# Kernel tuning notes

Hardware: AMD Instinct MI355X
Metric: run time of the kernel (lower is better)

The kernel has to match this reference:

```python
"""Two layers of a parallel-branch hybrid decoder trunk (Griffin-style gated merge).

Per layer (pre-RMSNorm, plain residual adds):
  h = RMSNorm(x)
  one combined input projection of h whose columns are partitioned into
    [MLA q-compression | MLA kv-compression + decoupled rope key |
     SWA-GQA q | SWA-GQA k | SWA-GQA v | memory cross-attn q | 3 branch gates]
  branch A: multi-head latent attention (DeepSeek-V3), causal, decoupled rotary key
  branch B: sliding-window (128) GQA with learned per-head sinks (gpt-oss), banded
            blocks, T5 relative-position bias (table shared by both layers)
  branch C: cross-attention (4 heads) into 256 memory tokens
  y = sum_b sigmoid(gate_b(h)) * (o_b @ W_o_b);  x += y @ W_out
  x += SquaredReLU-MLP(RMSNorm(x))
Final RMSNorm.

Inputs: x (BATCH, SEQ, D_MODEL) f32, mem (BATCH, 256, D_MODEL) f32, parameters.
Output: (BATCH, SEQ, D_MODEL).
"""
import math
import jax, jax.numpy as jnp
from jax import lax

D_MODEL = 1024
BATCH = 1
SEQ = 16384
DEPTH = 2

MLA_HEADS = 8
MLA_Q_LORA = 256
MLA_KV_LORA = 128
MLA_NOPE = 64
MLA_ROPE = 32
MLA_V = 64
Q_BLOCK = 128
ROPE_THETA = 10000.0
SWA_HEADS = 8
SWA_KV_HEADS = 2
SWA_HD = 64
WINDOW = 128
BLOCK = 128
REL_BUCKETS = 32
REL_MAX_DIST = 128
MEM_LEN = 256
MEM_HEADS = 4
MEM_HD = 128
N_BRANCH = 3
D_FF = 4 * D_MODEL
EPS = 1e-6

IN_SIZES = (
    MLA_Q_LORA,
    MLA_KV_LORA + MLA_ROPE,
    SWA_HEADS * SWA_HD,
    SWA_KV_HEADS * SWA_HD,
    SWA_KV_HEADS * SWA_HD,
    MEM_HEADS * MEM_HD,
    N_BRANCH * D_MODEL,
)
IN_COLS = sum(IN_SIZES)


def rms_norm(x, g):
    x32 = x.astype(jnp.float32)
    y = x32 * lax.rsqrt(jnp.mean(x32 * x32, axis=-1, keepdims=True) + EPS)
    return y.astype(x.dtype) * g


def split_points():
    pts, acc = [], 0
    for s in IN_SIZES[:-1]:
        acc += s
        pts.append(acc)
    return pts


def rope_tables(seq):
    pos = jnp.arange(seq, dtype=jnp.float32)
    inv = 1.0 / (ROPE_THETA ** (jnp.arange(0, MLA_ROPE, 2, dtype=jnp.float32) / MLA_ROPE))
    ang = pos[:, None] * inv[None, :]
    return jnp.cos(ang), jnp.sin(ang)


def apply_rope(t, cos, sin):
    cos = cos.astype(t.dtype)
    sin = sin.astype(t.dtype)
    t1, t2 = jnp.split(t, 2, axis=-1)
    return jnp.concatenate([t1 * cos - t2 * sin, t2 * cos + t1 * sin], axis=-1)


def t5_bucket(dist):
    """Causal (unidirectional) T5 bucket of non-negative distance q-k."""
    n = jnp.maximum(dist, 0)
    max_exact = REL_BUCKETS // 2
    nf = jnp.maximum(n, 1).astype(jnp.float32)
    large = max_exact + (jnp.log(nf / max_exact) / math.log(REL_MAX_DIST / max_exact)
                         * (REL_BUCKETS - max_exact)).astype(jnp.int32)
    large = jnp.minimum(large, REL_BUCKETS - 1)
    return jnp.where(n < max_exact, n, large)


def mla_attention(q_nope, q_rope, k_nope, k_rope, v):
    """Causal MLA over 128-query blocks.
    q_nope (B,S,H,NOPE), q_rope (B,S,H,ROPE), k_nope (B,S,H,NOPE), k_rope (B,S,ROPE) shared,
    v (B,S,H,V) -> (B,S,H*V)."""
    B, S = q_nope.shape[0], q_nope.shape[1]
    nb = S // Q_BLOCK
    scale = (MLA_NOPE + MLA_ROPE) ** -0.5
    k_pos = jnp.arange(S)

    def to_blocks(t):
        return jnp.moveaxis(t.reshape(B, nb, Q_BLOCK, *t.shape[2:]), 1, 0)

    def one_block(args):
        qn, qr, i = args
        s = (jnp.einsum('bqhd,bkhd->bhqk', qn, k_nope)
             + jnp.einsum('bqhd,bkd->bhqk', qr, k_rope)).astype(jnp.float32) * scale
        q_pos = i * Q_BLOCK + jnp.arange(Q_BLOCK)
        s = jnp.where(k_pos[None, :] <= q_pos[:, None], s, -jnp.inf)
        p = jax.nn.softmax(s, axis=-1).astype(v.dtype)
        return jnp.einsum('bhqk,bkhd->bqhd', p, v)

    out = lax.map(one_block, (to_blocks(q_nope), to_blocks(q_rope), jnp.arange(nb)))
    return jnp.moveaxis(out, 0, 1).reshape(B, S, MLA_HEADS * MLA_V)


def swa_attention(q, k, v, rel_bias, sinks):
    """Sliding-window GQA with T5 bias and per-head sink logits, banded blocks.
    q (B,S,SWA_HEADS,HD), k/v (B,S,SWA_KV_HEADS,HD), rel_bias (BUCKETS,SWA_HEADS),
    sinks (SWA_HEADS,) -> (B,S,SWA_HEADS*HD)."""
    B, S = q.shape[0], q.shape[1]
    nb = S // BLOCK
    G, R = SWA_KV_HEADS, SWA_HEADS // SWA_KV_HEADS
    qb = q.reshape(B, nb, BLOCK, G, R, SWA_HD)
    kb = k.reshape(B, nb, BLOCK, G, SWA_HD)
    vb = v.reshape(B, nb, BLOCK, G, SWA_HD)

    def with_prev(t):
        prev = jnp.pad(t, ((0, 0), (1, 0), (0, 0), (0, 0), (0, 0)))[:, :-1]
        return jnp.concatenate([prev, t], axis=2)

    kk, vv = with_prev(kb), with_prev(vb)
    s = jnp.einsum('bnqgrd,bnkgd->bngrqk', qb, kk).astype(jnp.float32) * (SWA_HD ** -0.5)

    qi = jnp.arange(BLOCK)[:, None]
    kj = jnp.arange(2 * BLOCK)[None, :]
    dist = qi + BLOCK - kj
    bias = rel_bias.astype(jnp.float32)[t5_bucket(dist)]
    bias = jnp.transpose(bias, (2, 0, 1)).reshape(G, R, BLOCK, 2 * BLOCK)
    band = (dist >= 0) & (dist < WINDOW)
    has_prev = (jnp.arange(nb) > 0)[:, None, None] | (kj >= BLOCK)[None]
    valid = band[None] & has_prev
    s = jnp.where(valid[None, :, None, None], s + bias, -jnp.inf)

    sink = jnp.broadcast_to(sinks.astype(jnp.float32).reshape(1, 1, G, R, 1, 1),
                            s.shape[:-1] + (1,))
    p = jax.nn.softmax(jnp.concatenate([s, sink], axis=-1), axis=-1)[..., :-1].astype(v.dtype)
    o = jnp.einsum('bngrqk,bnkgd->bnqgrd', p, vv)
    return o.reshape(B, S, SWA_HEADS * SWA_HD)


def mem_attention(q, km, vm):
    """Cross-attention into memory tokens. q (B,S,Hm,Dm), km/vm (B,M,Hm,Dm) -> (B,S,Hm*Dm)."""
    B, S = q.shape[0], q.shape[1]
    s = jnp.einsum('bshd,bmhd->bhsm', q, km).astype(jnp.float32) * (MEM_HD ** -0.5)
    p = jax.nn.softmax(s, axis=-1).astype(vm.dtype)
    return jnp.einsum('bhsm,bmhd->bshd', p, vm).reshape(B, S, MEM_HEADS * MEM_HD)


def setup_inputs(seed: int = 0) -> dict:
    key = jax.random.key(seed)
    ks = jax.random.split(key, 24)

    def nrm(k, shape, scale):
        return jax.random.normal(k, shape, jnp.float32) * scale

    def gain(k, shape):
        return 1.0 + 0.02 * jax.random.normal(k, shape, jnp.float32)

    L, D = DEPTH, D_MODEL
    return {
        "x": nrm(ks[0], (BATCH, SEQ, D), 1.0),
        "mem": nrm(ks[1], (BATCH, MEM_LEN, D), 1.0),
        "rel_bias": nrm(ks[2], (REL_BUCKETS, SWA_HEADS), 0.5),
        "attn_norm": gain(ks[3], (L, D)),
        "mem_norm": gain(ks[4], (L, D)),
        "w_in": nrm(ks[5], (L, D, IN_COLS), D ** -0.5),
        "b_gate": nrm(ks[6], (L, N_BRANCH * D), 0.02),
        "mla_q_norm": gain(ks[7], (L, MLA_Q_LORA)),
        "w_uq": nrm(ks[8], (L, MLA_Q_LORA, MLA_HEADS * (MLA_NOPE + MLA_ROPE)), MLA_Q_LORA ** -0.5),
        "mla_kv_norm": gain(ks[9], (L, MLA_KV_LORA)),
        "w_ukv": nrm(ks[10], (L, MLA_KV_LORA, MLA_HEADS * (MLA_NOPE + MLA_V)), MLA_KV_LORA ** -0.5),
        "attn_sinks": nrm(ks[11], (L, SWA_HEADS), 0.5),
        "w_mem_kv": nrm(ks[12], (L, D, 2 * MEM_HEADS * MEM_HD), D ** -0.5),
        "w_o_mla": nrm(ks[13], (L, MLA_HEADS * MLA_V, D), (MLA_HEADS * MLA_V) ** -0.5),
        "w_o_swa": nrm(ks[14], (L, SWA_HEADS * SWA_HD, D), (SWA_HEADS * SWA_HD) ** -0.5),
        "w_o_mem": nrm(ks[15], (L, MEM_HEADS * MEM_HD, D), (MEM_HEADS * MEM_HD) ** -0.5),
        "w_out": nrm(ks[16], (L, D, D), D ** -0.5),
        "mlp_norm": gain(ks[17], (L, D)),
        "w_up": nrm(ks[18], (L, D, D_FF), D ** -0.5),
        "w_down": nrm(ks[19], (L, D_FF, D), D_FF ** -0.5),
        "final_norm": gain(ks[20], (D,)),
    }


def reference(x, mem, rel_bias, attn_norm, mem_norm, w_in, b_gate, mla_q_norm, w_uq,
              mla_kv_norm, w_ukv, attn_sinks, w_mem_kv, w_o_mla, w_o_swa, w_o_mem,
              w_out, mlp_norm, w_up, w_down, final_norm):
    B, S, D = x.shape
    cos, sin = rope_tables(S)
    pts = split_points()

    for l in range(DEPTH):
        h = rms_norm(x, attn_norm[l])
        proj = h @ w_in[l]
        c_q, kv_a, q_s, k_s, v_s, q_m, gates = jnp.split(proj, pts, axis=-1)

        c_q = rms_norm(c_q, mla_q_norm[l])
        q = (c_q @ w_uq[l]).reshape(B, S, MLA_HEADS, MLA_NOPE + MLA_ROPE)
        q_nope = q[..., :MLA_NOPE]
        q_pe = apply_rope(q[..., MLA_NOPE:], cos[:, None, :], sin[:, None, :])
        c_kv = rms_norm(kv_a[..., :MLA_KV_LORA], mla_kv_norm[l])
        k_pe = apply_rope(kv_a[..., MLA_KV_LORA:], cos, sin)
        kv = (c_kv @ w_ukv[l]).reshape(B, S, MLA_HEADS, MLA_NOPE + MLA_V)
        o_mla = mla_attention(q_nope, q_pe, kv[..., :MLA_NOPE], k_pe, kv[..., MLA_NOPE:])

        o_swa = swa_attention(q_s.reshape(B, S, SWA_HEADS, SWA_HD),
                              k_s.reshape(B, S, SWA_KV_HEADS, SWA_HD),
                              v_s.reshape(B, S, SWA_KV_HEADS, SWA_HD),
                              rel_bias, attn_sinks[l])

        mn = rms_norm(mem, mem_norm[l])
        kvm = (mn @ w_mem_kv[l]).reshape(mem.shape[0], MEM_LEN, 2, MEM_HEADS, MEM_HD)
        o_mem = mem_attention(q_m.reshape(B, S, MEM_HEADS, MEM_HD), kvm[:, :, 0], kvm[:, :, 1])

        g = jax.nn.sigmoid(gates + b_gate[l]).reshape(B, S, N_BRANCH, D)
        y = (g[..., 0, :] * (o_mla @ w_o_mla[l])
             + g[..., 1, :] * (o_swa @ w_o_swa[l])
             + g[..., 2, :] * (o_mem @ w_o_mem[l]))
        x = x + y @ w_out[l]

        h = rms_norm(x, mlp_norm[l])
        x = x + jnp.square(jax.nn.relu(h @ w_up[l])) @ w_down[l]

    return rms_norm(x, final_norm)
```

## Files before the change

kernel.hip:

```cpp
#include <hip/hip_runtime.h>
#include <hip/hip_cooperative_groups.h>
#include <cstdio>
#include <cstdint>
namespace cg = cooperative_groups;
namespace pg8 {
#define PG8_LAS __attribute__((address_space(3)))
typedef unsigned short bf16_t;
typedef short bf16x8 __attribute__((ext_vector_type(8)));
typedef float f32x4 __attribute__((ext_vector_type(4)));
typedef unsigned u32x4 __attribute__((ext_vector_type(4)));
constexpr int BM = 256, BK = 64, HALF = 128, HTB = HALF * BK * 2  , STAGE_BYTES = 8 * HTB, NXCD = 8, WGM = 8;

__host__ __device__ __forceinline__ int lds_byte(int r, int c) { const int st = (r >> 4) * 2 + (c >> 5), rr = r & 15, cc = c & 31, ob = rr * 64 + cc * 2; return st * 1024 + (ob ^ (((ob >> 9) & 1) << 5)); }
__host__ __device__ __forceinline__ void stage_rc(int b, int& R, int& C) { const int st = b / 1024, sb = b % 1024, swz = sb ^ (((sb >> 9) & 1) << 5); R = (st >> 1) * 16 + swz / 64; C = (st & 1) * 32 + (swz % 64) / 2; }
__host__ __device__ __forceinline__ int perm32(int rho) { const int n = rho >> 4, i = rho & 15; return 8 * (i >> 2) + 4 * n + (i & 3); }

struct Unit { int pm, pn; };
struct Gemm { const bf16_t* A; const bf16_t* Bt; int M, N, K; };

struct StaticOrder {
    int nM, nN, nwg, G, c;
    __host__ __device__ void init(int M, int N, int G_, int c_) { nM = M / BM; nN = N / BM; nwg = nM * nN; G = G_; c = c_; }
    __host__ __device__ bool next(int i, Unit& u) const {
        const long L = (long)i * G + c; if (L >= nwg) return false;
        int wgid = (int)L; { const int q = nwg / NXCD, r = nwg % NXCD, xcd = wgid % NXCD, off = wgid / NXCD; wgid = (xcd < r ? xcd * (q + 1) : r * (q + 1) + (xcd - r) * q) + off; }
        const int nig = WGM * nN, gid = wgid / nig, fm = gid * WGM, gsz = (nM - fm) < WGM ? (nM - fm) : WGM;
        u.pm = fm + ((wgid % nig) % gsz); u.pn = (wgid % nig) / gsz; return true;
    }
    __device__ __forceinline__ void a_ready(const Unit&) const {}
    __device__ __forceinline__ void done(const Unit&) const {}
};

__device__ __forceinline__ unsigned cvt_pk_bf16(float lo, float hi) { unsigned r; asm volatile("v_cvt_pk_bf16_f32 %0, %1, %2" : "=v"(r) : "v"(lo), "v"(hi)); return r; }
typedef float f32x2 __attribute__((ext_vector_type(2)));
template <class Epi, class Sched, bool ALIGN_EPI = false, bool SP2 = false>
__device__ __forceinline__ void gemm_phase(PG8_LAS unsigned char* lds, const Gemm g, const Sched& S, const Epi& E) {
    int tid_o = threadIdx.x; asm volatile("" : "+v"(tid_o));
    const int tid = tid_o, wid = __builtin_amdgcn_readfirstlane(tid >> 6), lane = tid & 63, wr = wid >> 2, wc = wid & 3, fr = lane & 15, fq = lane >> 4;
    const int K = g.K, nt = K / BK;
    unsigned voffA[2], voffB[2];
#pragma unroll
    for (int i = 0; i < 2; ++i) { int R, C; stage_rc(tid * 16 + i * 8192, R, C); const int Rb = Epi::PERM ? ((R & ~31) + perm32(R & 31)) : R;
        voffA[i] = (unsigned)(R * K + C) * 2u; voffB[i] = (unsigned)(Rb * K + C) * 2u; }
    const size_t kstep = (size_t)(BK * 2);
    const size_t hstep = (size_t)HALF * K * 2;
    const size_t tstep = 2 * hstep;
    const unsigned ldsw = (unsigned)wid * 1024u;
    const int aoff = lds_byte(wr * 64 + fr, fq * 8), boff = lds_byte(wc * 32 + fr, fq * 8);
#define PG8_SA(b, h) (((b) * 2 + (h)) * HTB)
#define PG8_SB(b, h) ((4 + (b) * 2 + (h)) * HTB)
#define PG8_STAGE(bufoff, gbase, voff) do { _Pragma("unroll") for (int _i = 0; _i < 2; ++_i) \
        __builtin_amdgcn_global_load_lds((const unsigned*)((const char*)(gbase) + (voff)[_i]), (PG8_LAS unsigned*)(lds + (bufoff) + ldsw + _i * 8192), 16, 0, 0); } while (0)
#define PG8_LDA(dst, b, h) do { _Pragma("unroll") for (int m = 0; m < 4; ++m) _Pragma("unroll") for (int k = 0; k < 2; ++k) dst[m][k] = *(const PG8_LAS bf16x8*)(lds + PG8_SA(b, h) + aoff + m * 2048 + k * 1024); } while (0)
#define PG8_LDB(dst, b, h) do { _Pragma("unroll") for (int n = 0; n < 2; ++n) _Pragma("unroll") for (int k = 0; k < 2; ++k) dst[n][k] = *(const PG8_LAS bf16x8*)(lds + PG8_SB(b, h) + boff + n * 2048 + k * 1024); } while (0)
#define PG8_MMA(ai, bj, At, Bt) do { __builtin_amdgcn_s_setprio(1); _Pragma("unroll") for (int m = 0; m < 4; ++m) _Pragma("unroll") for (int n = 0; n < 2; ++n) _Pragma("unroll") for (int k = 0; k < 2; ++k) \
        acc[ai][bj][m][n] = __builtin_amdgcn_mfma_f32_16x16x32_bf16(Bt[n][k], At[m][k], acc[ai][bj][m][n], 0, 0, 0); __builtin_amdgcn_s_setprio(0); } while (0)
#define PG8_WAIT_V(n) asm volatile("s_waitcnt vmcnt(" #n ")" ::: "memory")
#define PG8_WAIT_L(n) asm volatile("s_waitcnt lgkmcnt(" #n ")" ::: "memory")
#define PG8_BAR __builtin_amdgcn_s_barrier()
#define PG8_SCHED __builtin_amdgcn_sched_barrier(0)
    Unit cur, nxt; int ui = 0;
    if (!S.next(0, cur)) return;
    f32x4 acc[2][2][4][2];
#pragma unroll
    for (int a = 0; a < 2; ++a)
#pragma unroll
        for (int b = 0; b < 2; ++b)
#pragma unroll
            for (int m = 0; m < 4; ++m)
#pragma unroll
                for (int n = 0; n < 2; ++n) acc[a][b][m][n] = (f32x4){0.f, 0.f, 0.f, 0.f};
    bf16x8 At[4][2], B0[2][2], B1[2][2];
    const char* cA = (const char*)g.A + (size_t)cur.pm * tstep; const char* cB = (const char*)g.Bt + (size_t)cur.pn * tstep;
    S.a_ready(cur);
    if constexpr (SP2) {
        PG8_STAGE(PG8_SB(0, 0), cB, voffB); PG8_STAGE(PG8_SB(0, 1), cB + hstep, voffB); PG8_STAGE(PG8_SA(0, 0), cA, voffA); PG8_STAGE(PG8_SA(0, 1), cA + hstep, voffA);
        if (wr == 1) PG8_BAR;
        PG8_WAIT_V(2); PG8_BAR;
        PG8_STAGE(PG8_SB(1, 0), cB + kstep, voffB); PG8_STAGE(PG8_SA(1, 0), cA + kstep, voffA); PG8_STAGE(PG8_SB(1, 1), cB + hstep + kstep, voffB);
        PG8_WAIT_V(6); PG8_BAR;
    } else {
        PG8_STAGE(PG8_SB(0, 0), cB, voffB); PG8_STAGE(PG8_SA(0, 0), cA, voffA); PG8_STAGE(PG8_SB(0, 1), cB + hstep, voffB); PG8_STAGE(PG8_SA(0, 1), cA + hstep, voffA);
        if (wr == 1) PG8_BAR;
        PG8_WAIT_V(4); PG8_BAR;
        PG8_STAGE(PG8_SB(1, 0), cB + kstep, voffB); PG8_STAGE(PG8_SA(1, 0), cA + kstep, voffA); PG8_STAGE(PG8_SB(1, 1), cB + hstep + kstep, voffB);
        PG8_WAIT_V(6); PG8_BAR;
    }
    for (;;) {
        const bool has_next = S.next(ui + 1, nxt);
        const char* nA = has_next ? (const char*)g.A + (size_t)nxt.pm * tstep : cA; const char* nB = has_next ? (const char*)g.Bt + (size_t)nxt.pn * tstep : cB;
        for (int t = 0; t < nt; t += 2) {
            const bool last = (t == nt - 2);
            const char* a1 = cA + (size_t)(t + 1) * kstep;
            const char* a2 = last ? nA : cA + (size_t)(t + 2) * kstep; const char* b2 = last ? nB : cB + (size_t)(t + 2) * kstep;
            const char* a3 = a2 + kstep; const char* b3 = b2 + kstep;
            if (last && has_next) S.a_ready(nxt);
            if constexpr (SP2) {
            PG8_LDB(B0, 0, 0); PG8_LDB(B1, 0, 1); PG8_SCHED; PG8_LDA(At, 0, 0); PG8_STAGE(PG8_SA(1, 1), a1 + hstep, voffA);
            PG8_WAIT_V(8); PG8_WAIT_L(0); PG8_BAR; PG8_MMA(0, 0, At, B0); PG8_MMA(0, 1, At, B1); PG8_BAR; PG8_SCHED;
            PG8_LDA(At, 0, 1); PG8_STAGE(PG8_SB(0, 0), b2, voffB); PG8_STAGE(PG8_SB(0, 1), b2 + hstep, voffB); PG8_STAGE(PG8_SA(0, 0), a2, voffA);
            PG8_WAIT_V(8); PG8_WAIT_L(0); PG8_BAR; PG8_MMA(1, 0, At, B0); PG8_MMA(1, 1, At, B1); PG8_BAR; PG8_SCHED;
            PG8_LDB(B0, 1, 0); PG8_LDB(B1, 1, 1); PG8_SCHED; PG8_LDA(At, 1, 0); PG8_STAGE(PG8_SA(0, 1), a2 + hstep, voffA);
            PG8_WAIT_V(8); PG8_WAIT_L(0); PG8_BAR; PG8_MMA(0, 0, At, B0); PG8_MMA(0, 1, At, B1); PG8_BAR; PG8_SCHED;
            PG8_LDA(At, 1, 1); PG8_STAGE(PG8_SB(1, 0), b3, voffB); PG8_STAGE(PG8_SB(1, 1), b3 + hstep, voffB); PG8_STAGE(PG8_SA(1, 0), a3, voffA);
            PG8_WAIT_V(8); PG8_WAIT_L(0); PG8_BAR; PG8_MMA(1, 0, At, B0); PG8_MMA(1, 1, At, B1); PG8_BAR; PG8_SCHED;
            } else {
            PG8_LDB(B0, 0, 0); PG8_SCHED; PG8_LDA(At, 0, 0); PG8_STAGE(PG8_SA(1, 1), a1 + hstep, voffA);
            PG8_WAIT_L(8); PG8_BAR; PG8_WAIT_L(0); PG8_MMA(0, 0, At, B0); PG8_BAR; PG8_SCHED;
            PG8_LDB(B1, 0, 1); PG8_STAGE(PG8_SB(0, 0), b2, voffB);
            PG8_BAR; PG8_WAIT_L(0); PG8_MMA(0, 1, At, B1); PG8_BAR;
            PG8_LDA(At, 0, 1); PG8_STAGE(PG8_SA(0, 0), a2, voffA);
            PG8_BAR; PG8_WAIT_L(0); PG8_MMA(1, 0, At, B0); PG8_BAR; PG8_SCHED;
            PG8_STAGE(PG8_SB(0, 1), b2 + hstep, voffB);
            PG8_WAIT_V(6); PG8_BAR; PG8_MMA(1, 1, At, B1); PG8_BAR;
            PG8_LDB(B0, 1, 0); PG8_SCHED; PG8_LDA(At, 1, 0); PG8_STAGE(PG8_SA(0, 1), a2 + hstep, voffA);
            PG8_WAIT_L(8); PG8_BAR; PG8_WAIT_L(0); PG8_MMA(0, 0, At, B0); PG8_BAR; PG8_SCHED;
            PG8_LDB(B1, 1, 1); PG8_STAGE(PG8_SB(1, 0), b3, voffB);
            PG8_BAR; PG8_WAIT_L(0); PG8_MMA(0, 1, At, B1); PG8_BAR;
            PG8_LDA(At, 1, 1); PG8_STAGE(PG8_SA(1, 0), a3, voffA);
            PG8_BAR; PG8_WAIT_L(0); PG8_MMA(1, 0, At, B0); PG8_BAR; PG8_SCHED;
            PG8_STAGE(PG8_SB(1, 1), b3 + hstep, voffB);
            PG8_WAIT_V(6); PG8_BAR; PG8_MMA(1, 1, At, B1); PG8_BAR;
            }
        }
        if constexpr (ALIGN_EPI) { if (wr == 0) PG8_BAR; }
        if constexpr (!Epi::AFTER_DRAIN) { E(acc, cur, wr, wc, fr, fq); S.done(cur); }
        if (!has_next) break;
#pragma unroll
        for (int a = 0; a < 2; ++a)
#pragma unroll
            for (int b = 0; b < 2; ++b)
#pragma unroll
                for (int m = 0; m < 4; ++m)
#pragma unroll
                    for (int n = 0; n < 2; ++n) acc[a][b][m][n] = (f32x4){0.f, 0.f, 0.f, 0.f};
        cur = nxt; cA = nA; cB = nB; ++ui;
        if constexpr (ALIGN_EPI) { if (wr == 1) PG8_BAR; }
    }
    PG8_WAIT_V(0);
    if constexpr (!ALIGN_EPI) { if (wr == 0) PG8_BAR; }
    PG8_BAR;
    if constexpr (Epi::AFTER_DRAIN) { E.fused(acc, cur, wr, wc, fr, fq, lds, wid, lane); S.done(cur); }
#undef PG8_SA
#undef PG8_SB
#undef PG8_STAGE
#undef PG8_LDA
#undef PG8_LDB
#undef PG8_MMA
#undef PG8_WAIT_V
#undef PG8_WAIT_L
#undef PG8_BAR
#undef PG8_SCHED
}
}

typedef unsigned short bf16_t;
typedef short bf16x8 __attribute__((ext_vector_type(8)));
typedef float f32x4 __attribute__((ext_vector_type(4)));
typedef float f32x2 __attribute__((ext_vector_type(2)));
typedef float f32x16 __attribute__((ext_vector_type(16)));
typedef unsigned u32x4 __attribute__((ext_vector_type(4)));
typedef unsigned u32x2 __attribute__((ext_vector_type(2)));
typedef __bf16 bf16x2_t __attribute__((ext_vector_type(2)));
#define LAS __attribute__((address_space(3)))

constexpr int S = 16384, D = 1024, DFF = 4096, NL = 2, MEML = 256;
constexpr int INCOLS = 4768;
constexpr float EPS = 1e-6f;
constexpr float LOG2E = 1.4426950408889634f;
constexpr float QS_SCALE = 0.125f * LOG2E;
constexpr float QM_SCALE = 0.08838834764831845f * LOG2E;
constexpr float QMLA_SCALE = 0.10206207261596575f * LOG2E;

constexpr size_t W_IN = 0;
constexpr size_t W_G = W_IN + (size_t)1792 * 1024;
constexpr size_t W_UQ = W_G + (size_t)3072 * 1024;
constexpr size_t W_UKV = W_UQ + (size_t)768 * 256;
constexpr size_t W_MEM = W_UKV + (size_t)1024 * 128;
constexpr size_t W_O = W_MEM + (size_t)1024 * 1024;
constexpr size_t W_OUT = W_O + (size_t)3 * 1024 * 512;
constexpr size_t W_UP = W_OUT + (size_t)1024 * 1024;
constexpr size_t W_DOWN = W_UP + (size_t)4096 * 1024;
constexpr size_t W_LAYER_ELEMS = W_DOWN + (size_t)1024 * 4096;
constexpr size_t MiB = 1u << 20;
constexpr size_t W_LAYER_BYTES = 34 * MiB;
static_assert(W_LAYER_ELEMS * 2 <= W_LAYER_BYTES, "weights");
constexpr size_t WS_W = 0;
constexpr size_t WS_XB = 68 * MiB;
constexpr size_t WS_SMALL = 100 * MiB;
constexpr size_t WS_RS = WS_SMALL;
constexpr size_t WS_RSTDM = WS_RS + 9 * (size_t)S * 4;
constexpr size_t WS_BIAS = WS_RSTDM + 1024;
constexpr size_t WS_ROPE = WS_BIAS + 4096;
constexpr size_t WS_MEMB = WS_ROPE + (size_t)S * 16 * 8;
constexpr size_t WS_KMEM = WS_MEMB + (size_t)256 * 1024 * 2;
constexpr size_t WS_VMEM = WS_KMEM + (size_t)256 * 512 * 2;
constexpr size_t WS_PTAB = WS_VMEM + (size_t)256 * 512 * 2;
constexpr size_t WS_BG = WS_PTAB + 64;
constexpr size_t WS_SINK = WS_BG + 2 * 3072 * 4;
constexpr size_t WS_FN = WS_SINK + 64;
constexpr size_t WS_BAR = WS_FN + 4096;
static_assert(WS_BAR + 16384 <= 104 * MiB, "small region");
constexpr size_t WS_H = 104 * MiB;
constexpr size_t WS_QMLA = 104 * MiB;
constexpr size_t WS_KMLA = 128 * MiB;
constexpr size_t WS_VMLA = 152 * MiB;
constexpr size_t WS_QS = 168 * MiB;
constexpr size_t WS_KS = 184 * MiB;
constexpr size_t WS_VS = 188 * MiB;
constexpr size_t WS_QM = 192 * MiB;
constexpr size_t WS_CQ = 208 * MiB;
constexpr size_t WS_CKV = 216 * MiB;
constexpr size_t WS_OMLA = 220 * MiB;
constexpr size_t WS_T = 104 * MiB;
constexpr size_t WS_YB = 136 * MiB;
static_assert(WS_OMLA + (size_t)S * 512 * 2 <= 256 * MiB, "ws");

struct Args {
    const float* in[21];
    float* out; unsigned char* ws;
};
enum { I_X = 0, I_MEM, I_RELB, I_ATTN_NORM, I_MEM_NORM, I_W_IN, I_B_GATE, I_QNORM, I_W_UQ, I_KVNORM, I_W_UKV, I_SINKS, I_W_MEMKV, I_WO_MLA, I_WO_SWA, I_WO_MEM, I_W_OUT, I_MLP_NORM, I_W_UP, I_W_DOWN, I_FNORM };

__device__ __forceinline__ unsigned cvtpk(float lo, float hi) { f32x2 v = {lo, hi}; bf16x2_t b = __builtin_convertvector(v, bf16x2_t); return __builtin_bit_cast(unsigned, b); }
__device__ __forceinline__ float bf_lo(unsigned u) { return __uint_as_float(u << 16); }
__device__ __forceinline__ float bf_hi(unsigned u) { return __uint_as_float(u & 0xffff0000u); }
__device__ __forceinline__ float wave_sum(float v) {
#pragma unroll
    for (int o = 1; o < 64; o <<= 1) v += __shfl_xor(v, o);
    return v;
}

enum { M_WIN = 0, M_MEM, M_UQ, M_UKV, M_GATE, M_Z, M_RES, M_UP };
struct Epi {
    static constexpr bool PERM = true, AFTER_DRAIN = false;
    int mode, br, layer; unsigned char* ws;
    __device__ __forceinline__ void store8(bf16_t* dst, const f32x4& a, const f32x4& b) const {
        u32x4 w; w.x = cvtpk(a[0], a[1]); w.y = cvtpk(a[2], a[3]); w.z = cvtpk(b[0], b[1]); w.w = cvtpk(b[2], b[3]);
        *(u32x4*)dst = w;
    }
    __device__ __forceinline__ float sq8(const f32x4& a0, const f32x4& a1) const { return (a0[0]*a0[0] + a0[1]*a0[1]) + (a0[2]*a0[2] + a0[3]*a0[3]) + (a1[0]*a1[0] + a1[1]*a1[1]) + (a1[2]*a1[2] + a1[3]*a1[3]); }
    __device__ __forceinline__ void operator()(const f32x4 (&acc)[2][2][4][2], const pg8::Unit& u, int wr, int wc, int fr_in, int fq_in) const {
        int fr = fr_in, fq = fq_in; asm volatile("" : "+v"(fr), "+v"(fq));
        const int pn = u.pn;
        float* RS = (float*)(ws + WS_RS);
        const float* rs_in = RS + (size_t)(4 * layer) * S; float inv_k = 1.0f / 1024.0f;
        if (mode == M_MEM) rs_in = (const float*)(ws + WS_RSTDM);
        if (mode == M_UQ) { rs_in = RS + (size_t)(4 * layer + 1) * S; inv_k = 1.0f / 256.0f; }
        if (mode == M_UKV) { rs_in = RS + (size_t)(4 * layer + 2) * S; inv_k = 1.0f / 128.0f; }
        if (mode == M_UP) rs_in = RS + (size_t)(4 * layer + 3) * S;
        float* rs_out = RS + (size_t)(4 * layer + 1) * S;
        if (mode == M_WIN && pn == 1) rs_out = RS + (size_t)(4 * layer + 2) * S;
        if (mode == M_RES) rs_out = RS + (size_t)(4 * layer + 3 + br) * S;
        const float* resid = nullptr; float* X = nullptr;
        if (mode == M_RES) { X = *(float* const*)(ws + WS_PTAB + 8); resid = (layer == 0 && br == 0) ? *(const float* const*)(ws + WS_PTAB) : X; }
#pragma unroll
        for (int ai = 0; ai < 2; ++ai)
#pragma unroll
            for (int m = 0; m < 4; ++m) {
                const int row = u.pm * 256 + ai * 128 + wr * 64 + m * 16 + fr;
                float sc = 1.f;
                if (mode == M_MEM) sc = rs_in[row];
                else if (mode != M_Z && mode != M_RES) sc = __builtin_amdgcn_rsqf(rs_in[row] * inv_k + EPS);
                if (mode == M_UQ) sc *= QMLA_SCALE;
                float ss = 0.f;
#pragma unroll
                for (int bj = 0; bj < 2; ++bj) {
                    const int ct = bj * 128 + wc * 32 + 8 * fq;
                    f32x4 a0 = acc[ai][bj][m][0] * sc, a1 = acc[ai][bj][m][1] * sc;
                    switch (mode) {
                    case M_WIN: {
                        if (pn == 0) { store8((bf16_t*)(ws + WS_CQ) + (size_t)row * 256 + ct, a0, a1); ss += sq8(a0, a1); }
                        else if (pn == 1) {
                            if (bj == 0) { store8((bf16_t*)(ws + WS_CKV) + (size_t)row * 128 + ct, a0, a1); ss += sq8(a0, a1); }
                            else if (wc == 0) {
                                const f32x2* cs = (const f32x2*)(ws + WS_ROPE) + (size_t)row * 16 + 4 * fq;
                                f32x4 o1, o2;
#pragma unroll
                                for (int e = 0; e < 4; ++e) { const f32x2 c = cs[e]; o1[e] = a0[e] * c.x - a1[e] * c.y; o2[e] = a1[e] * c.x + a0[e] * c.y; }
                                u32x2 w1, w2; w1.x = cvtpk(o1[0], o1[1]); w1.y = cvtpk(o1[2], o1[3]); w2.x = cvtpk(o2[0], o2[1]); w2.y = cvtpk(o2[2], o2[3]);
                                bf16_t* kr = (bf16_t*)(ws + WS_KMLA) + (size_t)row * 768 + 64 + 4 * fq;
#pragma unroll
                                for (int hh = 0; hh < 8; ++hh) { *(u32x2*)(kr + hh * 96) = w1; *(u32x2*)(kr + hh * 96 + 16) = w2; }
                            }
                        }
                        else if (pn < 4) { store8((bf16_t*)(ws + WS_QS) + (size_t)row * 512 + (pn - 2) * 256 + ct, a0 * QS_SCALE, a1 * QS_SCALE); }
                        else if (pn == 4) { if (bj == 0) store8((bf16_t*)(ws + WS_KS) + (size_t)row * 128 + ct, a0, a1); else store8((bf16_t*)(ws + WS_VS) + (size_t)row * 128 + ct - 128, a0, a1); }
                        else { store8((bf16_t*)(ws + WS_QM) + (size_t)row * 512 + (pn - 5) * 256 + ct, a0 * QM_SCALE, a1 * QM_SCALE); }
                    } break;
                    case M_MEM: {
                        if (pn < 2) store8((bf16_t*)(ws + WS_KMEM) + (size_t)row * 512 + pn * 256 + ct, a0, a1);
                        else store8((bf16_t*)(ws + WS_VMEM) + (size_t)row * 512 + (pn - 2) * 256 + ct, a0, a1);
                    } break;
                    case M_UQ: {
                        if (pn < 2) { const int c = pn * 256 + ct; store8((bf16_t*)(ws + WS_QMLA) + (size_t)row * 768 + (c >> 6) * 96 + (c & 63), a0, a1); }
                        else {
                            const int head = 4 * bj + wc;
                            const f32x2* cs = (const f32x2*)(ws + WS_ROPE) + (size_t)row * 16 + 4 * fq;
                            f32x4 o1, o2;
#pragma unroll
                            for (int e = 0; e < 4; ++e) { const f32x2 c = cs[e]; o1[e] = a0[e] * c.x - a1[e] * c.y; o2[e] = a1[e] * c.x + a0[e] * c.y; }
                            u32x2 w1, w2; w1.x = cvtpk(o1[0], o1[1]); w1.y = cvtpk(o1[2], o1[3]); w2.x = cvtpk(o2[0], o2[1]); w2.y = cvtpk(o2[2], o2[3]);
                            bf16_t* qrp = (bf16_t*)(ws + WS_QMLA) + (size_t)row * 768 + head * 96 + 64 + 4 * fq;
                            *(u32x2*)qrp = w1; *(u32x2*)(qrp + 16) = w2;
                        }
                    } break;
                    case M_UKV: {
                        if (pn < 2) { const int c = pn * 256 + ct; store8((bf16_t*)(ws + WS_KMLA) + (size_t)row * 768 + (c >> 6) * 96 + (c & 63), a0, a1); }
                        else store8((bf16_t*)(ws + WS_VMLA) + (size_t)row * 512 + (pn - 2) * 256 + ct, a0, a1);
                    } break;
                    case M_GATE: {
                        const int c = pn * 256 + ct;
                        const float* bg = (const float*)(ws + WS_BG) + layer * 3072 + br * 1024 + c;
                        const f32x4 b0 = *(const f32x4*)bg, b1 = *(const f32x4*)(bg + 4);
                        f32x4 g0, g1;
#pragma unroll
                        for (int e = 0; e < 4; ++e) { g0[e] = __builtin_amdgcn_rcpf(1.f + __builtin_amdgcn_exp2f(-(a0[e] + b0[e]) * LOG2E)); g1[e] = __builtin_amdgcn_rcpf(1.f + __builtin_amdgcn_exp2f(-(a1[e] + b1[e]) * LOG2E)); }
                        store8((bf16_t*)(ws + WS_T) + (size_t)row * 1024 + c, g0, g1);
                    } break;
                    case M_Z: {
                        const int c = pn * 256 + ct;
                        const u32x4 t = *(const u32x4*)((bf16_t*)(ws + WS_T) + (size_t)row * 1024 + c);
                        bf16_t* yp = (bf16_t*)(ws + WS_YB) + (size_t)row * 1024 + c;
                        f32x4 y0 = {0.f, 0.f, 0.f, 0.f}, y1 = {0.f, 0.f, 0.f, 0.f};
                        if (br > 0) { const u32x4 yo = *(const u32x4*)yp;
                            y0 = (f32x4){bf_lo(yo.x), bf_hi(yo.x), bf_lo(yo.y), bf_hi(yo.y)}; y1 = (f32x4){bf_lo(yo.z), bf_hi(yo.z), bf_lo(yo.w), bf_hi(yo.w)}; }
                        y0 += a0 * (f32x4){bf_lo(t.x), bf_hi(t.x), bf_lo(t.y), bf_hi(t.y)};
                        y1 += a1 * (f32x4){bf_lo(t.z), bf_hi(t.z), bf_lo(t.w), bf_hi(t.w)};
                        store8(yp, y0, y1);
                    } break;
                    case M_RES: {
                        const int c = pn * 256 + ct;
                        const f32x4 x0 = *(const f32x4*)(resid + (size_t)row * 1024 + c) + a0, x1 = *(const f32x4*)(resid + (size_t)row * 1024 + c + 4) + a1;
                        *(f32x4*)(X + (size_t)row * 1024 + c) = x0; *(f32x4*)(X + (size_t)row * 1024 + c + 4) = x1;
                        store8((bf16_t*)(ws + WS_XB) + (size_t)row * 1024 + c, x0, x1);
                        ss += sq8(x0, x1);
                    } break;
                    default: {
                        f32x4 r0, r1;
#pragma unroll
                        for (int e = 0; e < 4; ++e) { const float v0 = fmaxf(a0[e], 0.f), v1 = fmaxf(a1[e], 0.f); r0[e] = v0 * v0; r1[e] = v1 * v1; }
                        store8((bf16_t*)(ws + WS_H) + (size_t)row * 4096 + pn * 256 + ct, r0, r1);
                    } break;
                    }
                }
                if (mode == M_RES || (mode == M_WIN && pn < 2)) {
                    ss += __shfl_xor(ss, 16); ss += __shfl_xor(ss, 32);
                    if (fq == 0) atomicAdd(rs_out + row, ss);
                }
            }
    }
};

__device__ __forceinline__ int crow(int i, int h) { return (i & 3) + 8 * (i >> 2) + 4 * h; }
#define MFMA32(a, b, c) __builtin_amdgcn_mfma_f32_32x32x16_bf16((a), (b), (c), 0, 0, 0)

template <int DQK, int DV, int MODE>
__device__ __forceinline__ void attn_unit(LAS unsigned char* lds, const bf16_t* Q, int qpitch, const bf16_t* K, int kpitch, const bf16_t* V, int vpitch,
                                          bf16_t* O, int opitch, int q0, int t_begin, int t_end, const float* biasrow, float sink_l2, int tid) {
    constexpr int KSTR = (DQK + 8) * 2, VSTR = 144, KBUF = 64 * KSTR, VBUF = DV * VSTR;
    constexpr int NKC = DQK / 8, NKCH = 64 * NKC, KIT = (NKCH + 511) / 512, VIT = DV / 64, NC = DQK / 16, NDB = DV / 32;
    constexpr int OFF_K = 0, OFF_V = 2 * KBUF, OFF_BIAS = 2 * KBUF + 2 * VBUF;
    static_assert(OFF_BIAS + 512 <= 131072, "attention lds");
    const int lane = tid & 63, w = __builtin_amdgcn_readfirstlane(tid >> 6), r = lane & 31, h = lane >> 5;
    const int R0 = q0 + 32 * w;
    LAS float* biasl = (LAS float*)(lds + OFF_BIAS);
    if (MODE == 1) { if (tid < 128) biasl[tid] = biasrow[tid]; }
    bf16x8 qr[NC];
#pragma unroll
    for (int c = 0; c < NC; ++c) qr[c] = *(const bf16x8*)(Q + (size_t)(R0 + r) * qpitch + 16 * c + 8 * h);
    u32x4 kst[KIT], vst[VIT];
    const int vpos = (lane & ~15) | (((lane >> 2) & 1) << 3) | (((lane >> 3) & 1) << 2) | (lane & 3);
#define ATT_LOAD(t) do { \
        _Pragma("unroll") for (int i_ = 0; i_ < KIT; ++i_) { const int c_ = tid + 512 * i_; if (c_ < NKCH) { const int row_ = c_ / NKC, col_ = c_ % NKC; \
            kst[i_] = *(const u32x4*)(K + (size_t)(64 * (t) + row_) * kpitch + col_ * 8); } } \
        _Pragma("unroll") for (int i_ = 0; i_ < VIT; ++i_) vst[i_] = *(const u32x4*)(V + (size_t)(64 * (t) + lane) * vpitch + (w + 8 * i_) * 8); } while (0)
#define ATT_STORE(buf) do { \
        _Pragma("unroll") for (int i_ = 0; i_ < KIT; ++i_) { const int c_ = tid + 512 * i_; if (c_ < NKCH) { const int row_ = c_ / NKC, col_ = c_ % NKC; \
            *(LAS u32x4*)(lds + OFF_K + (buf) * KBUF + row_ * KSTR + col_ * 16) = kst[i_]; } } \
        _Pragma("unroll") for (int i_ = 0; i_ < VIT; ++i_) { LAS unsigned short* vd_ = (LAS unsigned short*)(lds + OFF_V + (buf) * VBUF + ((w + 8 * i_) * 8) * VSTR + vpos * 2); \
            const u32x4 v_ = vst[i_]; \
            vd_[0 * (VSTR / 2)] = (unsigned short)(v_.x & 0xffffu); vd_[1 * (VSTR / 2)] = (unsigned short)(v_.x >> 16); \
            vd_[2 * (VSTR / 2)] = (unsigned short)(v_.y & 0xffffu); vd_[3 * (VSTR / 2)] = (unsigned short)(v_.y >> 16); \
            vd_[4 * (VSTR / 2)] = (unsigned short)(v_.z & 0xffffu); vd_[5 * (VSTR / 2)] = (unsigned short)(v_.z >> 16); \
            vd_[6 * (VSTR / 2)] = (unsigned short)(v_.w & 0xffffu); vd_[7 * (VSTR / 2)] = (unsigned short)(v_.w >> 16); } } while (0)

    float mrun = (MODE == 1) ? sink_l2 : -INFINITY;
    float lrun = (MODE == 1 && h == 0) ? 1.f : 0.f;
    f32x16 o[NDB];
#pragma unroll
    for (int db = 0; db < NDB; ++db)
#pragma unroll
        for (int i = 0; i < 16; ++i) o[db][i] = 0.f;

    ATT_LOAD(t_begin);
    ATT_STORE(0);
    __syncthreads();
    for (int t = t_begin; t < t_end; ++t) {
        const int buf = (t - t_begin) & 1;
        const bool more = (t + 1 < t_end);
        if (more) ATT_LOAD(t + 1);
        bool skip = false;
        if (MODE == 0) skip = (64 * t > R0 + 31);
        if (MODE == 1) skip = (64 * t > R0 + 31) || (64 * t + 63 < R0 - 127);
        if (!skip) {
            f32x16 p0, p1;
#pragma unroll
            for (int i = 0; i < 16; ++i) { p0[i] = 0.f; p1[i] = 0.f; }
            const LAS unsigned char* kp = lds + OFF_K + buf * KBUF + r * KSTR + h * 16;
#pragma unroll
            for (int c = 0; c < NC; ++c) {
                const bf16x8 k0 = *(const LAS bf16x8*)(kp + c * 32);
                const bf16x8 k1 = *(const LAS bf16x8*)(kp + 32 * KSTR + c * 32);
                p0 = MFMA32(k0, qr[c], p0); p1 = MFMA32(k1, qr[c], p1);
            }
            const int qa = R0 + r;
            if (MODE == 0) {
                if (64 * t + 63 > R0) {
#pragma unroll
                    for (int i = 0; i < 16; ++i) { const int kv = 64 * t + crow(i, h); if (kv > qa) p0[i] = -INFINITY; if (kv + 32 > qa) p1[i] = -INFINITY; }
                }
            }
            if (MODE == 1) {
#pragma unroll
                for (int i = 0; i < 16; ++i) { const int d0 = qa - (64 * t + crow(i, h)), d1 = d0 - 32;
                    const float b0 = biasl[d0 & 127], b1 = biasl[d1 & 127];
                    p0[i] = (d0 >= 0 && d0 < 128) ? p0[i] + b0 : -INFINITY; p1[i] = (d1 >= 0 && d1 < 128) ? p1[i] + b1 : -INFINITY; }
            }
            float mx = fmaxf(p0[0], p1[0]);
#pragma unroll
            for (int i = 1; i < 16; ++i) mx = fmaxf(mx, fmaxf(p0[i], p1[i]));
            mx = fmaxf(mx, __shfl_xor(mx, 32));
            const float mnew = fmaxf(mrun, mx);
            const float alpha = __builtin_amdgcn_exp2f(mrun - mnew);
            mrun = mnew;
            float ls = 0.f;
#pragma unroll
            for (int i = 0; i < 16; ++i) { p0[i] = __builtin_amdgcn_exp2f(p0[i] - mnew); p1[i] = __builtin_amdgcn_exp2f(p1[i] - mnew); ls += p0[i] + p1[i]; }
            lrun = lrun * alpha + ls;
#pragma unroll
            for (int db = 0; db < NDB; ++db)
#pragma unroll
                for (int i = 0; i < 16; ++i) o[db][i] *= alpha;
            bf16x8 pa[4];
#pragma unroll
            for (int s = 0; s < 4; ++s) {
                u32x4 pk;
                if (s < 2) { pk.x = cvtpk(p0[8 * s + 0], p0[8 * s + 1]); pk.y = cvtpk(p0[8 * s + 2], p0[8 * s + 3]); pk.z = cvtpk(p0[8 * s + 4], p0[8 * s + 5]); pk.w = cvtpk(p0[8 * s + 6], p0[8 * s + 7]); }
                else { const int s2 = s - 2; pk.x = cvtpk(p1[8 * s2 + 0], p1[8 * s2 + 1]); pk.y = cvtpk(p1[8 * s2 + 2], p1[8 * s2 + 3]); pk.z = cvtpk(p1[8 * s2 + 4], p1[8 * s2 + 5]); pk.w = cvtpk(p1[8 * s2 + 6], p1[8 * s2 + 7]); }
                pa[s] = __builtin_bit_cast(bf16x8, pk);
            }
            const LAS unsigned char* vp = lds + OFF_V + buf * VBUF + r * VSTR + h * 16;
#pragma unroll
            for (int db = 0; db < NDB; ++db)
#pragma unroll
                for (int s = 0; s < 4; ++s) {
                    const bf16x8 vf = *(const LAS bf16x8*)(vp + db * 32 * VSTR + s * 32);
                    o[db] = MFMA32(vf, pa[s], o[db]);
                }
        }
        if (more) ATT_STORE(buf ^ 1);
        __syncthreads();
    }
    lrun += __shfl_xor(lrun, 32);
    const float inv = 1.f / lrun;
    bf16_t* orow = O + (size_t)(R0 + r) * opitch;
#pragma unroll
    for (int db = 0; db < NDB; ++db)
#pragma unroll
        for (int g = 0; g < 4; ++g) {
            u32x2 wv; wv.x = cvtpk(o[db][4 * g + 0] * inv, o[db][4 * g + 1] * inv); wv.y = cvtpk(o[db][4 * g + 2] * inv, o[db][4 * g + 3] * inv);
            *(u32x2*)(orow + 32 * db + 8 * g + 4 * h) = wv;
        }
#undef ATT_LOAD
#undef ATT_STORE
}

constexpr float ATT_THR = 8.0f;
__device__ __forceinline__ float max3f(float a, float b, float c) { return __builtin_fmaxf(__builtin_fmaxf(a, b), c); }
template <int DQK>
__device__ __forceinline__ void att_qk(f32x16& s0, f32x16& s1, const LAS unsigned char* kp, const bf16x8 (&qr)[DQK / 16], const f32x16& negm) {
    constexpr int NC = DQK / 16, KSTR = (DQK + 8) * 2;
#pragma unroll
    for (int c = 0; c < NC; ++c) {
        const bf16x8 k0 = *(const LAS bf16x8*)(kp + c * 32);
        const bf16x8 k1 = *(const LAS bf16x8*)(kp + 32 * KSTR + c * 32);
        if (c == 0) { s0 = MFMA32(k0, qr[0], negm); s1 = MFMA32(k1, qr[0], negm); }
        else { s0 = MFMA32(k0, qr[c], s0); s1 = MFMA32(k1, qr[c], s1); }
    }
}
template <int MODE>
__device__ __forceinline__ void att_pre(f32x16& s0, f32x16& s1, f32x16 (&o)[2], f32x16& negm, float& mhat, float& lrun, bool& first, int t, int R0, int qa, int h, const LAS float* biasl) {
    if (MODE == 0) {
        if (64 * t + 63 > R0) {
#pragma unroll
            for (int i = 0; i < 16; ++i) { const int kv = 64 * t + crow(i, h); if (kv > qa) s0[i] = -INFINITY; if (kv + 32 > qa) s1[i] = -INFINITY; }
        }
    }
    if (MODE == 1) {
#pragma unroll
        for (int i = 0; i < 16; ++i) { const int d0 = qa - (64 * t + crow(i, h)), d1 = d0 - 32;
            const float b0 = biasl[d0 & 127], b1 = biasl[d1 & 127];
            s0[i] = (d0 >= 0 && d0 < 128) ? s0[i] + b0 : -INFINITY; s1[i] = (d1 >= 0 && d1 < 128) ? s1[i] + b1 : -INFINITY; }
    }
    float a = max3f(s0[0], s0[1], s1[0]), b = max3f(s0[2], s0[3], s1[1]); a = max3f(a, s1[2], s1[3]);
#pragma unroll
    for (int i = 4; i < 16; i += 4) { a = max3f(a, s0[i], s0[i + 1]); b = max3f(b, s0[i + 2], s0[i + 3]); a = max3f(a, s1[i], s1[i + 1]); b = max3f(b, s1[i + 2], s1[i + 3]); }
    float rm = __builtin_fmaxf(a, b);
    { auto rr = __builtin_amdgcn_permlane32_swap(__float_as_uint(rm), __float_as_uint(rm), false, false); rm = __builtin_fmaxf(__uint_as_float(rr[0]), __uint_as_float(rr[1])); }
    if (first || __any(rm > ATT_THR)) {
        const float dl = first ? rm : __builtin_fmaxf(rm, 0.f);
        mhat += dl;
#pragma unroll
        for (int i = 0; i < 16; ++i) { s0[i] -= dl; s1[i] -= dl; }
#pragma unroll
        for (int i = 0; i < 16; ++i) negm[i] = -mhat;
        if (!first) { const float f = __builtin_amdgcn_exp2f(-dl); lrun *= f;
#pragma unroll
            for (int i = 0; i < 16; ++i) { o[0][i] *= f; o[1][i] *= f; } }
        first = false;
    }
}
__device__ __forceinline__ void att_post(f32x16& s0, f32x16& s1, float& lrun, bf16x8 (&pa)[4]) {
    float ls = 0.f;
#pragma unroll
    for (int i = 0; i < 16; ++i) { s0[i] = __builtin_amdgcn_exp2f(s0[i]); s1[i] = __builtin_amdgcn_exp2f(s1[i]); ls += s0[i] + s1[i]; }
    lrun += ls;
#pragma unroll
    for (int s = 0; s < 2; ++s) {
        u32x4 pk; pk.x = cvtpk(s0[8 * s + 0], s0[8 * s + 1]); pk.y = cvtpk(s0[8 * s + 2], s0[8 * s + 3]); pk.z = cvtpk(s0[8 * s + 4], s0[8 * s + 5]); pk.w = cvtpk(s0[8 * s + 6], s0[8 * s + 7]);
        pa[s] = __builtin_bit_cast(bf16x8, pk);
        u32x4 pq; pq.x = cvtpk(s1[8 * s + 0], s1[8 * s + 1]); pq.y = cvtpk(s1[8 * s + 2], s1[8 * s + 3]); pq.z = cvtpk(s1[8 * s + 4], s1[8 * s + 5]); pq.w = cvtpk(s1[8 * s + 6], s1[8 * s + 7]);
        pa[2 + s] = __builtin_bit_cast(bf16x8, pq);
    }
}
__device__ __forceinline__ void att_pv(f32x16 (&o)[2], const bf16x8 (&pa)[4], const LAS unsigned char* vp) {
#pragma unroll
    for (int db = 0; db < 2; ++db)
#pragma unroll
        for (int s = 0; s < 4; ++s) {
            const bf16x8 vf = *(const LAS bf16x8*)(vp + db * 32 * 144 + s * 32);
            o[db] = MFMA32(vf, pa[s], o[db]);
        }
}
template <int DQK, int C_LO, int C_HI>
__device__ __forceinline__ void att_qk_part(f32x16& s0, f32x16& s1, const LAS unsigned char* kp, const bf16x8 (&qr)[DQK / 16], const f32x16& negm) {
    constexpr int KSTR = (DQK + 8) * 2;
#pragma unroll
    for (int c = C_LO; c < C_HI; ++c) {
        const bf16x8 k0 = *(const LAS bf16x8*)(kp + c * 32);
        const bf16x8 k1 = *(const LAS bf16x8*)(kp + 32 * KSTR + c * 32);
        if (c == 0) { s0 = MFMA32(k0, qr[0], negm); s1 = MFMA32(k1, qr[0], negm); }
        else { s0 = MFMA32(k0, qr[c], s0); s1 = MFMA32(k1, qr[c], s1); }
    }
}
__device__ __forceinline__ void att_post_half(f32x16& s, float& lrun, bf16x8& pa0, bf16x8& pa1) {
    float ls = 0.f;
#pragma unroll
    for (int i = 0; i < 16; ++i) { s[i] = __builtin_amdgcn_exp2f(s[i]); ls += s[i]; }
    lrun += ls;
    u32x4 pk; pk.x = cvtpk(s[0], s[1]); pk.y = cvtpk(s[2], s[3]); pk.z = cvtpk(s[4], s[5]); pk.w = cvtpk(s[6], s[7]);
    pa0 = __builtin_bit_cast(bf16x8, pk);
    u32x4 pq; pq.x = cvtpk(s[8], s[9]); pq.y = cvtpk(s[10], s[11]); pq.z = cvtpk(s[12], s[13]); pq.w = cvtpk(s[14], s[15]);
    pa1 = __builtin_bit_cast(bf16x8, pq);
}
template <int S_LO>
__device__ __forceinline__ void att_pv_half(f32x16 (&o)[2], const bf16x8& pa0, const bf16x8& pa1, const LAS unsigned char* vp) {
#pragma unroll
    for (int db = 0; db < 2; ++db) {
        const bf16x8 v0 = *(const LAS bf16x8*)(vp + db * 32 * 144 + S_LO * 32);
        const bf16x8 v1 = *(const LAS bf16x8*)(vp + db * 32 * 144 + (S_LO + 1) * 32);
        o[db] = MFMA32(v0, pa0, o[db]); o[db] = MFMA32(v1, pa1, o[db]);
    }
}
template <int DQK, int MODE>
__device__ __forceinline__ void attn_unit_pipe(LAS unsigned char* lds, const bf16_t* Q, int qpitch, const bf16_t* K, int kpitch, const bf16_t* V, int vpitch,
                                               bf16_t* O, int opitch, int q0, int t_begin, int t_end, const float* biasrow, float sink_l2, int tid_in) {
    int tid = tid_in; asm volatile("" : "+v"(tid));
    constexpr int DV = 64, KSTR = (DQK + 8) * 2, VSTR = 144, KBUF = 64 * KSTR, VBUF = DV * VSTR;
    constexpr int NKC = DQK / 8, NKCH = 64 * NKC, KIT = (NKCH + 511) / 512, NC = DQK / 16;
    constexpr int OFF_K = 0, OFF_V = 2 * KBUF, OFF_BIAS = 2 * KBUF + 2 * VBUF;
    const int lane = tid & 63, w = __builtin_amdgcn_readfirstlane(tid >> 6), r = lane & 31, h = lane >> 5;
    const int R0 = q0 + 32 * w, qa = R0 + r;
    LAS float* biasl = (LAS float*)(lds + OFF_BIAS);
    if (MODE == 1) { if (tid < 128) biasl[tid] = biasrow[tid]; }
    bf16x8 qr[NC];
#pragma unroll
    for (int c = 0; c < NC; ++c) qr[c] = *(const bf16x8*)(Q + (size_t)(R0 + r) * qpitch + 16 * c + 8 * h);
    u32x4 kst[KIT], vst;
    const int vpos = (lane & ~15) | (((lane >> 2) & 1) << 3) | (((lane >> 3) & 1) << 2) | (lane & 3);
#define ATP_LOADK(t) do { \
        _Pragma("unroll") for (int i_ = 0; i_ < KIT; ++i_) { const int c_ = tid + 512 * i_; if (c_ < NKCH) { const int row_ = c_ / NKC, col_ = c_ % NKC; \
            kst[i_] = *(const u32x4*)(K + (size_t)(64 * (t) + row_) * kpitch + col_ * 8); } } } while (0)
#define ATP_LOADV(t) do { vst = *(const u32x4*)(V + (size_t)(64 * (t) + lane) * vpitch + w * 8); } while (0)
#define ATP_STOREK(buf) do { \
        _Pragma("unroll") for (int i_ = 0; i_ < KIT; ++i_) { const int c_ = tid + 512 * i_; if (c_ < NKCH) { const int row_ = c_ / NKC, col_ = c_ % NKC; \
            *(LAS u32x4*)(lds + OFF_K + (buf) * KBUF + row_ * KSTR + col_ * 16) = kst[i_]; } } } while (0)
#define ATP_STOREV(buf) do { LAS unsigned short* vd_ = (LAS unsigned short*)(lds + OFF_V + (buf) * VBUF + (w * 8) * VSTR + vpos * 2); \
            vd_[0 * (VSTR / 2)] = (unsigned short)(vst.x & 0xffffu); vd_[1 * (VSTR / 2)] = (unsigned short)(vst.x >> 16); \
            vd_[2 * (VSTR / 2)] = (unsigned short)(vst.y & 0xffffu); vd_[3 * (VSTR / 2)] = (unsigned short)(vst.y >> 16); \
            vd_[4 * (VSTR / 2)] = (unsigned short)(vst.z & 0xffffu); vd_[5 * (VSTR / 2)] = (unsigned short)(vst.z >> 16); \
            vd_[6 * (VSTR / 2)] = (unsigned short)(vst.w & 0xffffu); vd_[7 * (VSTR / 2)] = (unsigned short)(vst.w >> 16); } while (0)
#define ATP_SKIP(t) ((MODE == 0) ? (64 * (t) > R0 + 31) : ((MODE == 1) ? ((64 * (t) > R0 + 31) || (64 * (t) + 63 < R0 - 127)) : false))

    float mhat = (MODE == 1) ? sink_l2 : 0.f;
    float lrun = (MODE == 1 && h == 0) ? 1.f : 0.f;
    bool first = (MODE != 1);
    f32x16 o[2], negm, sA0, sA1, sB0, sB1; bf16x8 pa[4];
#pragma unroll
    for (int i = 0; i < 16; ++i) { o[0][i] = 0.f; o[1][i] = 0.f; negm[i] = -mhat; sA0[i] = 0.f; sA1[i] = 0.f; sB0[i] = 0.f; sB1[i] = 0.f; }
    const LAS unsigned char* kbase = lds + OFF_K + r * KSTR + h * 16;
    const LAS unsigned char* vbase = lds + OFF_V + r * VSTR + h * 16;

    ATP_LOADK(t_begin); ATP_LOADV(t_begin); ATP_STOREK(0); ATP_STOREV(0);
    if (t_begin + 1 < t_end) { ATP_LOADK(t_begin + 1); ATP_STOREK(1); }
    __syncthreads();
    if (!ATP_SKIP(t_begin)) att_qk<DQK>(sA0, sA1, kbase, qr, negm);
    __syncthreads();
#define ATP_ITER_FAST(C0, C1, N0, N1, T) do { \
        const int t_ = (T); const int sc_ = (t_ - t_begin) & 1; \
        ATP_LOADK(t_ + 2); ATP_LOADV(t_ + 1); \
        const LAS unsigned char* kpn_ = kbase + (sc_ ^ 1) * KBUF; const LAS unsigned char* vpc_ = vbase + sc_ * VBUF; \
        att_pre<2>(C0, C1, o, negm, mhat, lrun, first, t_, R0, qa, h, biasl); \
        __builtin_amdgcn_sched_barrier(0); \
        att_qk_part<DQK, 0, NC>(N0, N1, kpn_, qr, negm); att_post_half(C0, lrun, pa[0], pa[1]); \
        __builtin_amdgcn_sched_barrier(0); \
        att_pv_half<0>(o, pa[0], pa[1], vpc_); att_post_half(C1, lrun, pa[2], pa[3]); \
        __builtin_amdgcn_sched_barrier(0); \
        att_pv_half<2>(o, pa[2], pa[3], vpc_); \
        ATP_STOREK(sc_); ATP_STOREV(sc_ ^ 1); \
        __syncthreads(); } while (0)
#define ATP_ITER_GEN(C0, C1, N0, N1, T) do { \
        const int t_ = (T); const bool m1_ = (t_ + 1 < t_end), m2_ = (t_ + 2 < t_end); \
        if (m2_) ATP_LOADK(t_ + 2); if (m1_) ATP_LOADV(t_ + 1); \
        const bool sk_ = ATP_SKIP(t_), skn_ = !m1_ || ATP_SKIP(t_ + 1); \
        const int sc_ = (t_ - t_begin) & 1; \
        const LAS unsigned char* kpn_ = kbase + (sc_ ^ 1) * KBUF; const LAS unsigned char* vpc_ = vbase + sc_ * VBUF; \
        if (!sk_) att_pre<MODE>(C0, C1, o, negm, mhat, lrun, first, t_, R0, qa, h, biasl); \
        if (!skn_) att_qk<DQK>(N0, N1, kpn_, qr, negm); \
        if (!sk_) { att_post(C0, C1, lrun, pa); att_pv(o, pa, vpc_); } \
        if (m2_) ATP_STOREK(sc_); if (m1_) ATP_STOREV(sc_ ^ 1); \
        __syncthreads(); } while (0)
    int t = t_begin;
    if (MODE == 0) {
        const int n_fast = (q0 >> 6) - 1;
        for (; t + 1 < n_fast; t += 2) { ATP_ITER_FAST(sA0, sA1, sB0, sB1, t); ATP_ITER_FAST(sB0, sB1, sA0, sA1, t + 1); }
    }
    for (; t < t_end; ++t) { ATP_ITER_GEN(sA0, sA1, sB0, sB1, t); sA0 = sB0; sA1 = sB1; }

    { auto rr = __builtin_amdgcn_permlane32_swap(__float_as_uint(lrun), __float_as_uint(lrun), false, false); lrun = __uint_as_float(rr[0]) + __uint_as_float(rr[1]); }
    const float inv = 1.f / lrun;
    bf16_t* orow = O + (size_t)(R0 + r) * opitch;
#pragma unroll
    for (int db = 0; db < 2; ++db)
#pragma unroll
        for (int g = 0; g < 4; ++g) {
            u32x2 wv; wv.x = cvtpk(o[db][4 * g + 0] * inv, o[db][4 * g + 1] * inv); wv.y = cvtpk(o[db][4 * g + 2] * inv, o[db][4 * g + 3] * inv);
            *(u32x2*)(orow + 32 * db + 8 * g + 4 * h) = wv;
        }
#undef ATP_LOADK
#undef ATP_LOADV
#undef ATP_STOREK
#undef ATP_STOREV
#undef ATP_SKIP
#undef ATP_ITER_FAST
#undef ATP_ITER_GEN
}

__device__ __forceinline__ int map_col(int kind, int off, int n) {
    switch (kind) {
    case 1: {
        if (n < 256) return n;
        if (n < 512) { const int j = n - 256; if (j < 128) return 256 + j; if (j < 160) { const int p = j - 128; return 384 + 16 * ((p >> 2) & 1) + 4 * (p >> 3) + (p & 3); } return -1; }
        if (n < 1024) return 416 + (n - 512);
        if (n < 1280) return 928 + (n - 1024);
        return 1184 + (n - 1280);
    }
    case 2: {
        if (n < 512) return (n >> 6) * 96 + (n & 63);
        const int j = n - 512, hd = j >> 5, p = j & 31; return hd * 96 + 64 + 16 * ((p >> 2) & 1) + 4 * (p >> 3) + (p & 3);
    }
    case 3: {
        if (n < 512) return (n >> 6) * 128 + (n & 63);
        const int j = n - 512; return (j >> 6) * 128 + 64 + (j & 63);
    }
    default: return off + n;
    }
}
__device__ __forceinline__ void conv_matrix(const float* W, int K, int Nsrc, const float* gain, bf16_t* WT, int Ndst, int kind, int off, LAS float* scr, int gw, int ngw, int lane) {
    const int nblk = Ndst / 64, nitems = (K / 64) * nblk;
    const int kq = lane >> 4, n4 = lane & 15;
    for (int it = gw; it < nitems; it += ngw) {
        const int kb = it / nblk, nb = it % nblk, k0 = 64 * kb, n0 = 64 * nb;
        const int src = map_col(kind, off, n0 + 4 * n4);
        f32x4 v[16];
#pragma unroll
        for (int i = 0; i < 16; ++i) { v[i] = (f32x4){0.f, 0.f, 0.f, 0.f}; if (src >= 0) v[i] = *(const f32x4*)(W + (size_t)(k0 + 4 * i + kq) * Nsrc + src); }
        if (gain) {
#pragma unroll
            for (int i = 0; i < 16; ++i) v[i] = v[i] * gain[k0 + 4 * i + kq];
        }
#pragma unroll
        for (int i = 0; i < 16; ++i) { LAS float* d = scr + (4 * i + kq) * 65 + 4 * n4; d[0] = v[i][0]; d[1] = v[i][1]; d[2] = v[i][2]; d[3] = v[i][3]; }
        asm volatile("s_waitcnt lgkmcnt(0)" ::: "memory");
        const int c = lane & 7;
#pragma unroll
        for (int j = 0; j < 8; ++j) { const int n = (lane >> 3) + 8 * j; const LAS float* sp = scr + (8 * c) * 65 + n;
            u32x4 o; o.x = cvtpk(sp[0 * 65], sp[1 * 65]); o.y = cvtpk(sp[2 * 65], sp[3 * 65]); o.z = cvtpk(sp[4 * 65], sp[5 * 65]); o.w = cvtpk(sp[6 * 65], sp[7 * 65]);
            *(u32x4*)(WT + (size_t)(n0 + n) * K + k0 + 8 * c) = o; }
        asm volatile("s_waitcnt lgkmcnt(0)" ::: "memory");
    }
}
__device__ __forceinline__ float row_to_bf16(const float* xrow, bf16_t* orow, int lane) {
    const f32x4* xr = (const f32x4*)xrow + lane;
    f32x4 v[4]; float s = 0.f;
#pragma unroll
    for (int j = 0; j < 4; ++j) { v[j] = xr[64 * j]; s += (v[j][0] * v[j][0] + v[j][1] * v[j][1]) + (v[j][2] * v[j][2] + v[j][3] * v[j][3]); }
    u32x2* o8 = (u32x2*)orow + lane;
#pragma unroll
    for (int j = 0; j < 4; ++j) { u32x2 wv; wv.x = cvtpk(v[j][0], v[j][1]); wv.y = cvtpk(v[j][2], v[j][3]); o8[64 * j] = wv; }
    return wave_sum(s);
}
__device__ __forceinline__ float rope_inv(int i) {
    const float t[16] = {1.000000000e+00f, 5.623413324e-01f, 3.162277639e-01f, 1.778279394e-01f, 1.000000015e-01f, 5.623412877e-02f, 3.162277862e-02f, 1.778279431e-02f,
                         9.999999776e-03f, 5.623413250e-03f, 3.162277862e-03f, 1.778279431e-03f, 1.000000047e-03f, 5.623413017e-04f, 3.162277862e-04f, 1.778279402e-04f};
    float r = t[0];
#pragma unroll
    for (int k = 1; k < 16; ++k) r = (i == k) ? t[k] : r;
    return r;
}

#define XB_TMO      128
#define XB_XCNT(j)  (256  + 64 * (j))
#define XB_XSUB(j)  (1280 + 64 * (j))
#define XB_XGEN(j)  (2304 + 64 * (j))
#define XB_TOP      3328
#define XB_TOPGEN   3392
#define XCD_BAR_WORDS 3456
#define XB_SPIN_CAP (1u << 18)

__device__ __forceinline__ unsigned xb_ld(unsigned* p)              { return __hip_atomic_load(p, __ATOMIC_RELAXED, __HIP_MEMORY_SCOPE_AGENT); }
__device__ __forceinline__ unsigned xb_add(unsigned* p, unsigned v) { return __hip_atomic_fetch_add(p, v, __ATOMIC_RELAXED, __HIP_MEMORY_SCOPE_AGENT); }
__device__ __forceinline__ unsigned xb_xcc_id() { return (unsigned)__builtin_amdgcn_s_getreg((3 << 11) | 20) & 0xFu; }
#define XB_SPIN(cond, bar) do { unsigned _sp = 0; while (cond) { __builtin_amdgcn_s_sleep(1); \
    if ((++_sp & 255u) == 0u) { if (xb_ld(&(bar)[XB_TMO])) break; if (_sp > XB_SPIN_CAP) { atomicAdd(&(bar)[XB_TMO], 1u); break; } } } } while (0)

struct XcdBarrier {
    unsigned* bar; unsigned x;
    volatile LAS unsigned* st;
};

__device__ __forceinline__ XcdBarrier xcd_barrier_post(unsigned* bar, volatile LAS unsigned* st) {
    XcdBarrier b; b.bar = bar; b.x = xb_xcc_id(); b.st = st;
    if (threadIdx.x == 0) (void)xb_add(&bar[XB_XCNT(b.x)], 1u);
    return b;
}
__device__ __forceinline__ void xcd_barrier_complete(unsigned* bar, unsigned x, unsigned& nloc, unsigned& nx) {
    const unsigned G = gridDim.x * gridDim.y * gridDim.z;
    unsigned sum, cnt, mine, sp = 0u;
    for (;;) {
        sum = 0u; cnt = 0u; mine = 0u;
#pragma unroll
        for (unsigned j = 0; j < 16; ++j) { const unsigned c = xb_ld(&bar[XB_XCNT(j)]); sum += c; cnt += (c > 0u) ? 1u : 0u; mine = (j == x) ? c : mine; }
        if (sum == G) break;
        __builtin_amdgcn_s_sleep(1);
        if ((++sp & 255u) == 0u) { if (xb_ld(&bar[XB_TMO])) break; if (sp > XB_SPIN_CAP) { atomicAdd(&bar[XB_TMO], 1u); break; } }
    }
    nloc = mine > 0u ? mine : 1u; nx = cnt > 0u ? cnt : 1u;
}

__device__ __forceinline__ void xcd_barrier(const XcdBarrier& b) {
    asm volatile("s_waitcnt vmcnt(0)" ::: "memory");
    __syncthreads();
    if (threadIdx.x == 0) {
        unsigned* bar = b.bar;
        __builtin_amdgcn_s_waitcnt(0);
        unsigned nloc = b.st[0], nx = b.st[1];
        if (nloc == 0u) { xcd_barrier_complete(bar, b.x, nloc, nx); b.st[0] = nloc; b.st[1] = nx; }
        const unsigned old = xb_add(&bar[XB_XSUB(b.x)], 1u);
        const unsigned gen = old / nloc;
        if (old + 1u == (gen + 1u) * nloc) {
            __builtin_amdgcn_fence(__ATOMIC_RELEASE, "agent");
            asm volatile("s_waitcnt vmcnt(0)" ::: "memory");
            const unsigned og = xb_add(&bar[XB_TOP], 1u);
            const unsigned tg = og / nx;
            if (og + 1u == (tg + 1u) * nx) xb_add(&bar[XB_TOPGEN], 1u);
            else XB_SPIN(xb_ld(&bar[XB_TOPGEN]) == tg, bar);
            __builtin_amdgcn_fence(__ATOMIC_ACQUIRE, "agent");
            xb_add(&bar[XB_XGEN(b.x)], 1u);
            asm volatile("s_waitcnt vmcnt(0)" ::: "memory");
        } else {
            XB_SPIN(xb_ld(&bar[XB_XGEN(b.x)]) == gen, bar);
            __builtin_amdgcn_fence(__ATOMIC_ACQUIRE, "agent");
            asm volatile("s_waitcnt vmcnt(0)" ::: "memory");
        }
    }
    __syncthreads();
}

constexpr int LDS_BYTES = 147456;
__global__ void __launch_bounds__(512, 2) fwd_mega(Args a) {
    extern __shared__ __attribute__((aligned(16))) unsigned char lds_raw[];
    LAS unsigned char* lds = (LAS unsigned char*)lds_raw;
    cg::grid_group grid = cg::this_grid();
    const int tid = threadIdx.x, lane = tid & 63, wave = __builtin_amdgcn_readfirstlane(tid >> 6);
    const int G = gridDim.x, bid = blockIdx.x;
    unsigned char* ws_k = a.ws;

    {
        unsigned char* ws = ws_k;
        bf16_t* XB = (bf16_t*)(ws + WS_XB);
        float* RS = (float*)(ws + WS_RS);
        LAS float* scr = (LAS float*)(lds + wave * 16896);
        const int gw = bid * 8 + wave, ngw = G * 8;
        for (int l = 0; l < NL; ++l) {
            bf16_t* WL = (bf16_t*)(ws + WS_W + (size_t)l * W_LAYER_BYTES);
            const float* an = a.in[I_ATTN_NORM] + l * D;
            conv_matrix(a.in[I_W_IN] + (size_t)l * D * INCOLS, D, INCOLS, an, WL + W_IN, 1792, 1, 0, scr, gw, ngw, lane);
            conv_matrix(a.in[I_W_IN] + (size_t)l * D * INCOLS, D, INCOLS, an, WL + W_G, 3072, 0, 1696, scr, gw, ngw, lane);
            conv_matrix(a.in[I_W_UQ] + (size_t)l * 256 * 768, 256, 768, a.in[I_QNORM] + l * 256, WL + W_UQ, 768, 2, 0, scr, gw, ngw, lane);
            conv_matrix(a.in[I_W_UKV] + (size_t)l * 128 * 1024, 128, 1024, a.in[I_KVNORM] + l * 128, WL + W_UKV, 1024, 3, 0, scr, gw, ngw, lane);
            conv_matrix(a.in[I_W_MEMKV] + (size_t)l * D * 1024, D, 1024, a.in[I_MEM_NORM] + l * D, WL + W_MEM, 1024, 0, 0, scr, gw, ngw, lane);
            conv_matrix(a.in[I_WO_MLA] + (size_t)l * 512 * D, 512, D, nullptr, WL + W_O, 1024, 0, 0, scr, gw, ngw, lane);
            conv_matrix(a.in[I_WO_SWA] + (size_t)l * 512 * D, 512, D, nullptr, WL + W_O + (size_t)1024 * 512, 1024, 0, 0, scr, gw, ngw, lane);
            conv_matrix(a.in[I_WO_MEM] + (size_t)l * 512 * D, 512, D, nullptr, WL + W_O + (size_t)2 * 1024 * 512, 1024, 0, 0, scr, gw, ngw, lane);
            conv_matrix(a.in[I_W_OUT] + (size_t)l * D * D, D, D, nullptr, WL + W_OUT, 1024, 0, 0, scr, gw, ngw, lane);
            conv_matrix(a.in[I_W_UP] + (size_t)l * D * DFF, D, DFF, a.in[I_MLP_NORM] + l * D, WL + W_UP, 4096, 0, 0, scr, gw, ngw, lane);
            conv_matrix(a.in[I_W_DOWN] + (size_t)l * DFF * D, DFF, D, nullptr, WL + W_DOWN, 1024, 0, 0, scr, gw, ngw, lane);
        }
        for (int m = gw; m < S; m += ngw) { const float ss = row_to_bf16(a.in[I_X] + (size_t)m * D, XB + (size_t)m * D, lane); if (lane == 0) RS[m] = ss; }
        { bf16_t* MEMB = (bf16_t*)(ws + WS_MEMB); float* RSTDM = (float*)(ws + WS_RSTDM);
          for (int m = gw; m < MEML; m += ngw) { const float ss = row_to_bf16(a.in[I_MEM] + (size_t)m * D, MEMB + (size_t)m * D, lane); if (lane == 0) RSTDM[m] = 1.0f / sqrtf(ss * (1.0f / D) + EPS); } }
        const int gt = bid * 512 + tid, ngt = G * 512;
        for (int i = gt; i < 8 * S; i += ngt) RS[S + i] = 0.f;
        { f32x2* ROPE = (f32x2*)(ws + WS_ROPE);
          for (int i = gt; i < S * 16; i += ngt) {
            const int pos = i >> 4, fi = i & 15;
            const float ang = (float)pos * rope_inv(fi);
            const double rev = (double)ang * 0.15915494309189535;
            const float fr = (float)(rev - __builtin_rint(rev));
            f32x2 cs; cs.x = __builtin_amdgcn_cosf(fr); cs.y = __builtin_amdgcn_sinf(fr);
            ROPE[i] = cs;
          } }
        { float* BIAS = (float*)(ws + WS_BIAS);
          for (int i = gt; i < 8 * 128; i += ngt) {
            const int hh = i >> 7, n = i & 127;
            int bucket = n;
            if (n >= 16) { const float lg = __builtin_amdgcn_logf((float)n * 0.0625f) * (16.0f / 3.0f); bucket = 16 + (int)lg; if (bucket > 31) bucket = 31; }
            BIAS[i] = a.in[I_RELB][bucket * 8 + hh] * LOG2E;
          } }
        { float* BG = (float*)(ws + WS_BG); float* SK = (float*)(ws + WS_SINK); float* FN = (float*)(ws + WS_FN);
          for (int i = gt; i < 2 * 3072; i += ngt) BG[i] = a.in[I_B_GATE][i];
          for (int i = gt; i < 16; i += ngt) SK[i] = a.in[I_SINKS][i] * LOG2E;
          for (int i = gt; i < 1024; i += ngt) FN[i] = a.in[I_FNORM][i];
          for (int i = gt; i < 4096; i += ngt) ((unsigned*)(ws + WS_BAR))[i] = 0u;
          if (gt == 0) { unsigned long long* pt = (unsigned long long*)(ws + WS_PTAB); pt[0] = (unsigned long long)(uintptr_t)a.in[I_X]; pt[1] = (unsigned long long)(uintptr_t)a.out; } }
    }
    if (tid < 2) ((volatile LAS unsigned*)(lds + 143360))[tid] = 0u;
    grid.sync();
    const XcdBarrier xbar = xcd_barrier_post((unsigned*)(ws_k + WS_BAR), (volatile LAS unsigned*)(lds + 143360));

    constexpr int NSTEPS = 14 * NL;
    for (int step = 0; step < NSTEPS; ++step) {
        bool do_sync = true;
        const int l = step / 14, k = step % 14;
        unsigned char* ws = ws_k; asm volatile("" : "+s"(ws));
        if (k == 4) {
            int tidv = threadIdx.x; asm volatile("" : "+v"(tidv));
            bf16_t* QMLA = (bf16_t*)(ws + WS_QMLA); bf16_t* KMLA = (bf16_t*)(ws + WS_KMLA); bf16_t* VMLA = (bf16_t*)(ws + WS_VMLA); bf16_t* OMLA = (bf16_t*)(ws + WS_OMLA);
            for (int u = bid; u < 256; u += G) {
                const int hh = u & 7, j = u >> 3;
                for (int kk = 0; kk < 2; ++kk) {
                    const int qb = kk == 0 ? 63 - j : j;
                    attn_unit_pipe<96, 0>(lds, QMLA + hh * 96, 768, KMLA + hh * 96, 768, VMLA + hh * 64, 512, OMLA + hh * 64, 512, 256 * qb, 0, 4 * (qb + 1), nullptr, 0.f, tidv);
                }
            }
            tidv = threadIdx.x; asm volatile("" : "+v"(tidv));
            bf16_t* QS = (bf16_t*)(ws + WS_QS); bf16_t* KS = (bf16_t*)(ws + WS_KS); bf16_t* VS = (bf16_t*)(ws + WS_VS);
            const float* BIAS = (const float*)(ws + WS_BIAS); const float* SK = (const float*)(ws + WS_SINK);
            for (int u = bid; u < 512; u += G) {
                const int hh = u >> 6, qb = u & 63, g = hh >> 2;
                const int tb = 4 * qb - 2 < 0 ? 0 : 4 * qb - 2;
                attn_unit<64, 64, 1>(lds, QS + hh * 64, 512, KS + g * 64, 128, VS + g * 64, 128, QS + hh * 64, 512, 256 * qb, tb, 4 * qb + 4, BIAS + hh * 128, SK[l * 8 + hh], tidv);
            }
            tidv = threadIdx.x; asm volatile("" : "+v"(tidv));
            bf16_t* QM = (bf16_t*)(ws + WS_QM); bf16_t* KMEM = (bf16_t*)(ws + WS_KMEM); bf16_t* VMEM = (bf16_t*)(ws + WS_VMEM);
            for (int u = bid; u < 256; u += G) {
                const int hh = u >> 6, qb = u & 63;
                attn_unit<128, 128, 2>(lds, QM + hh * 128, 512, KMEM + hh * 128, 512, VMEM + hh * 128, 512, QM + hh * 128, 512, 256 * qb, 0, 4, nullptr, 0.f, tidv);
            }
        } else {
            const bf16_t* WL = (const bf16_t*)(ws + WS_W + (size_t)l * W_LAYER_BYTES);
            const bf16_t* XB = (const bf16_t*)(ws + WS_XB);
            pg8::Gemm g{}; Epi E{}; int cid = bid;
            E.ws = ws; E.layer = l;
            switch (k) {
            case 0: g = pg8::Gemm{XB, WL + W_IN, S, 1792, 1024}; E.mode = M_WIN; do_sync = false; break;
            case 1: g = pg8::Gemm{(const bf16_t*)(ws + WS_MEMB), WL + W_MEM, MEML, 1024, 1024}; E.mode = M_MEM; cid = G - 1 - bid; break;
            case 2: g = pg8::Gemm{(const bf16_t*)(ws + WS_CQ), WL + W_UQ, S, 768, 256}; E.mode = M_UQ; do_sync = false; break;
            case 3: g = pg8::Gemm{(const bf16_t*)(ws + WS_CKV), WL + W_UKV, S, 1024, 128}; E.mode = M_UKV; cid = G - 1 - bid; break;
            case 5: case 7: case 9: { const int br = (k - 5) >> 1; g = pg8::Gemm{XB, WL + W_G + (size_t)br * 1024 * 1024, S, 1024, 1024}; E.mode = M_GATE; E.br = br; do_sync = false; } break;
            case 6: case 8: case 10: { const int br = (k - 6) >> 1; const bf16_t* Ab = (const bf16_t*)(ws + (br == 0 ? WS_OMLA : (br == 1 ? WS_QS : WS_QM)));
                    g = pg8::Gemm{Ab, WL + W_O + (size_t)br * 1024 * 512, S, 1024, 512}; E.mode = M_Z; E.br = br; do_sync = (k == 10); } break;
            case 11: g = pg8::Gemm{(const bf16_t*)(ws + WS_YB), WL + W_OUT, S, 1024, 1024}; E.mode = M_RES; E.br = 0; break;
            case 12: g = pg8::Gemm{XB, WL + W_UP, S, 4096, 1024}; E.mode = M_UP; break;
            default: g = pg8::Gemm{(const bf16_t*)(ws + WS_H), WL + W_DOWN, S, 1024, 4096}; E.mode = M_RES; E.br = 1; break;
            }
            pg8::StaticOrder SO; SO.init(g.M, g.N, G, cid);
            pg8::gemm_phase<Epi, pg8::StaticOrder, true, true>(lds, g, SO, E);
        }
        if (do_sync) xcd_barrier(xbar);
    }
    {
        unsigned char* ws = ws_k;
        int tidf = threadIdx.x; asm volatile("" : "+v"(tidf));
        const int lane = tidf & 63, wave = __builtin_amdgcn_readfirstlane(tidf >> 6);
        const int gw = bid * 8 + wave, ngw = G * 8;
        float* X = *(float* const*)(ws + WS_PTAB + 8);
        const float* rsf = (const float*)(ws + WS_RS) + (size_t)(4 * NL) * S;
        const f32x4* gn = (const f32x4*)(ws + WS_FN) + lane;
        for (int m = gw; m < S; m += ngw) {
            f32x4* xr = (f32x4*)(X + (size_t)m * D) + lane;
            const float rstd = 1.0f / sqrtf(rsf[m] * (1.0f / D) + EPS);
#pragma unroll
            for (int j = 0; j < 4; ++j) { f32x4 v = xr[64 * j]; v = v * rstd * gn[64 * j]; xr[64 * j] = v; }
        }
    }
}

extern "C" void kernel_launch(void* const* d_in, const int* in_sizes, int n_in, void* d_out, int out_size, void* d_ws, size_t ws_size, hipStream_t stream) {
    static int grid = 0;
    if (grid == 0) {
        int dev = 0, cus = 0, per_cu = 0;
        (void)hipGetDevice(&dev);
        (void)hipDeviceGetAttribute(&cus, hipDeviceAttributeMultiprocessorCount, dev);
        (void)hipFuncSetAttribute((const void*)fwd_mega, hipFuncAttributeMaxDynamicSharedMemorySize, LDS_BYTES);
        (void)hipOccupancyMaxActiveBlocksPerMultiprocessor(&per_cu, (const void*)fwd_mega, 512, LDS_BYTES);
        if (per_cu < 1) per_cu = 1;
        grid = cus * per_cu;
        if (grid <= 0) grid = 256;
    }
    Args a{};
    for (int i = 0; i < 21; ++i) a.in[i] = (const float*)d_in[i];
    a.out = (float*)d_out; a.ws = (unsigned char*)d_ws;
    void* args[] = {&a};
    hipError_t e = hipLaunchCooperativeKernel((void*)fwd_mega, dim3(grid), dim3(512), args, LDS_BYTES, stream);
    if (e != hipSuccess) fprintf(stderr, "cooperative launch failed: %s (grid %d)\n", hipGetErrorString(e), grid);
}
```

Before: 2.425 ms.

## Deepen MLA attention pipeline, transpose V layout, use global address space pointers

```diff
diff --git a/kernel.hip b/kernel.hip
--- a/kernel.hip
+++ b/kernel.hip
@@ -163,6 +163,7 @@
 typedef unsigned u32x2 __attribute__((ext_vector_type(2)));
 typedef __bf16 bf16x2_t __attribute__((ext_vector_type(2)));
 #define LAS __attribute__((address_space(3)))
+#define GAS __attribute__((address_space(1)))
 
 constexpr int S = 16384, D = 1024, DFF = 4096, NL = 2, MEML = 256;
 constexpr int INCOLS = 4768;
@@ -235,25 +236,26 @@
 struct Epi {
     static constexpr bool PERM = true, AFTER_DRAIN = false;
     int mode, br, layer; unsigned char* ws;
-    __device__ __forceinline__ void store8(bf16_t* dst, const f32x4& a, const f32x4& b) const {
+    __device__ __forceinline__ void store8(GAS bf16_t* dst, const f32x4& a, const f32x4& b) const {
         u32x4 w; w.x = cvtpk(a[0], a[1]); w.y = cvtpk(a[2], a[3]); w.z = cvtpk(b[0], b[1]); w.w = cvtpk(b[2], b[3]);
-        *(u32x4*)dst = w;
+        *(GAS u32x4*)dst = w;
     }
     __device__ __forceinline__ float sq8(const f32x4& a0, const f32x4& a1) const { return (a0[0]*a0[0] + a0[1]*a0[1]) + (a0[2]*a0[2] + a0[3]*a0[3]) + (a1[0]*a1[0] + a1[1]*a1[1]) + (a1[2]*a1[2] + a1[3]*a1[3]); }
     __device__ __forceinline__ void operator()(const f32x4 (&acc)[2][2][4][2], const pg8::Unit& u, int wr, int wc, int fr_in, int fq_in) const {
         int fr = fr_in, fq = fq_in; asm volatile("" : "+v"(fr), "+v"(fq));
         const int pn = u.pn;
-        float* RS = (float*)(ws + WS_RS);
-        const float* rs_in = RS + (size_t)(4 * layer) * S; float inv_k = 1.0f / 1024.0f;
-        if (mode == M_MEM) rs_in = (const float*)(ws + WS_RSTDM);
+        GAS unsigned char* wsg = (GAS unsigned char*)ws;
+        GAS float* RS = (GAS float*)(wsg + WS_RS);
+        const GAS float* rs_in = RS + (size_t)(4 * layer) * S; float inv_k = 1.0f / 1024.0f;
+        if (mode == M_MEM) rs_in = (const GAS float*)(wsg + WS_RSTDM);
         if (mode == M_UQ) { rs_in = RS + (size_t)(4 * layer + 1) * S; inv_k = 1.0f / 256.0f; }
         if (mode == M_UKV) { rs_in = RS + (size_t)(4 * layer + 2) * S; inv_k = 1.0f / 128.0f; }
         if (mode == M_UP) rs_in = RS + (size_t)(4 * layer + 3) * S;
-        float* rs_out = RS + (size_t)(4 * layer + 1) * S;
+        GAS float* rs_out = RS + (size_t)(4 * layer + 1) * S;
         if (mode == M_WIN && pn == 1) rs_out = RS + (size_t)(4 * layer + 2) * S;
         if (mode == M_RES) rs_out = RS + (size_t)(4 * layer + 3 + br) * S;
-        const float* resid = nullptr; float* X = nullptr;
-        if (mode == M_RES) { X = *(float* const*)(ws + WS_PTAB + 8); resid = (layer == 0 && br == 0) ? *(const float* const*)(ws + WS_PTAB) : X; }
+        const GAS float* resid = nullptr; GAS float* X = nullptr;
+        if (mode == M_RES) { X = (GAS float*)*(float* const GAS*)(wsg + WS_PTAB + 8); resid = (layer == 0 && br == 0) ? (const GAS float*)*(const float* const GAS*)(wsg + WS_PTAB) : X; }
 #pragma unroll
         for (int ai = 0; ai < 2; ++ai)
 #pragma unroll
@@ -270,60 +272,67 @@
                     f32x4 a0 = acc[ai][bj][m][0] * sc, a1 = acc[ai][bj][m][1] * sc;
                     switch (mode) {
                     case M_WIN: {
-                        if (pn == 0) { store8((bf16_t*)(ws + WS_CQ) + (size_t)row * 256 + ct, a0, a1); ss += sq8(a0, a1); }
+                        if (pn == 0) { store8((GAS bf16_t*)(wsg + WS_CQ) + (size_t)row * 256 + ct, a0, a1); ss += sq8(a0, a1); }
                         else if (pn == 1) {
-                            if (bj == 0) { store8((bf16_t*)(ws + WS_CKV) + (size_t)row * 128 + ct, a0, a1); ss += sq8(a0, a1); }
+                            if (bj == 0) { store8((GAS bf16_t*)(wsg + WS_CKV) + (size_t)row * 128 + ct, a0, a1); ss += sq8(a0, a1); }
                             else if (wc == 0) {
-                                const f32x2* cs = (const f32x2*)(ws + WS_ROPE) + (size_t)row * 16 + 4 * fq;
+                                const GAS f32x2* cs = (const GAS f32x2*)(wsg + WS_ROPE) + (size_t)row * 16 + 4 * fq;
                                 f32x4 o1, o2;
 #pragma unroll
                                 for (int e = 0; e < 4; ++e) { const f32x2 c = cs[e]; o1[e] = a0[e] * c.x - a1[e] * c.y; o2[e] = a1[e] * c.x + a0[e] * c.y; }
                                 u32x2 w1, w2; w1.x = cvtpk(o1[0], o1[1]); w1.y = cvtpk(o1[2], o1[3]); w2.x = cvtpk(o2[0], o2[1]); w2.y = cvtpk(o2[2], o2[3]);
-                                bf16_t* kr = (bf16_t*)(ws + WS_KMLA) + (size_t)row * 768 + 64 + 4 * fq;
-#pragma unroll
-                                for (int hh = 0; hh < 8; ++hh) { *(u32x2*)(kr + hh * 96) = w1; *(u32x2*)(kr + hh * 96 + 16) = w2; }
+                                GAS bf16_t* kr = (GAS bf16_t*)(wsg + WS_KMLA) + (size_t)row * 768 + 64 + 4 * fq;
+#pragma unroll
+                                for (int hh = 0; hh < 8; ++hh) { *(GAS u32x2*)(kr + hh * 96) = w1; *(GAS u32x2*)(kr + hh * 96 + 16) = w2; }
                             }
                         }
-                        else if (pn < 4) { store8((bf16_t*)(ws + WS_QS) + (size_t)row * 512 + (pn - 2) * 256 + ct, a0 * QS_SCALE, a1 * QS_SCALE); }
-                        else if (pn == 4) { if (bj == 0) store8((bf16_t*)(ws + WS_KS) + (size_t)row * 128 + ct, a0, a1); else store8((bf16_t*)(ws + WS_VS) + (size_t)row * 128 + ct - 128, a0, a1); }
-                        else { store8((bf16_t*)(ws + WS_QM) + (size_t)row * 512 + (pn - 5) * 256 + ct, a0 * QM_SCALE, a1 * QM_SCALE); }
+                        else if (pn < 4) { store8((GAS bf16_t*)(wsg + WS_QS) + (size_t)row * 512 + (pn - 2) * 256 + ct, a0 * QS_SCALE, a1 * QS_SCALE); }
+                        else if (pn == 4) { if (bj == 0) store8((GAS bf16_t*)(wsg + WS_KS) + (size_t)row * 128 + ct, a0, a1); else store8((GAS bf16_t*)(wsg + WS_VS) + (size_t)row * 128 + ct - 128, a0, a1); }
+                        else { store8((GAS bf16_t*)(wsg + WS_QM) + (size_t)row * 512 + (pn - 5) * 256 + ct, a0 * QM_SCALE, a1 * QM_SCALE); }
                     } break;
                     case M_MEM: {
-                        if (pn < 2) store8((bf16_t*)(ws + WS_KMEM) + (size_t)row * 512 + pn * 256 + ct, a0, a1);
-                        else store8((bf16_t*)(ws + WS_VMEM) + (size_t)row * 512 + (pn - 2) * 256 + ct, a0, a1);
+                        if (pn < 2) store8((GAS bf16_t*)(wsg + WS_KMEM) + (size_t)row * 512 + pn * 256 + ct, a0, a1);
+                        else store8((GAS bf16_t*)(wsg + WS_VMEM) + (size_t)row * 512 + (pn - 2) * 256 + ct, a0, a1);
                     } break;
                     case M_UQ: {
-                        if (pn < 2) { const int c = pn * 256 + ct; store8((bf16_t*)(ws + WS_QMLA) + (size_t)row * 768 + (c >> 6) * 96 + (c & 63), a0, a1); }
+                        if (pn < 2) { const int c = pn * 256 + ct; store8((GAS bf16_t*)(wsg + WS_QMLA) + (size_t)row * 768 + (c >> 6) * 96 + (c & 63), a0, a1); }
                         else {
                             const int head = 4 * bj + wc;
-                            const f32x2* cs = (const f32x2*)(ws + WS_ROPE) + (size_t)row * 16 + 4 * fq;
+                            const GAS f32x2* cs = (const GAS f32x2*)(wsg + WS_ROPE) + (size_t)row * 16 + 4 * fq;
                             f32x4 o1, o2;
 #pragma unroll
                             for (int e = 0; e < 4; ++e) { const f32x2 c = cs[e]; o1[e] = a0[e] * c.x - a1[e] * c.y; o2[e] = a1[e] * c.x + a0[e] * c.y; }
                             u32x2 w1, w2; w1.x = cvtpk(o1[0], o1[1]); w1.y = cvtpk(o1[2], o1[3]); w2.x = cvtpk(o2[0], o2[1]); w2.y = cvtpk(o2[2], o2[3]);
-                            bf16_t* qrp = (bf16_t*)(ws + WS_QMLA) + (size_t)row * 768 + head * 96 + 64 + 4 * fq;
-                            *(u32x2*)qrp = w1; *(u32x2*)(qrp + 16) = w2;
+                            GAS bf16_t* qrp = (GAS bf16_t*)(wsg + WS_QMLA) + (size_t)row * 768 + head * 96 + 64 + 4 * fq;
+                            *(GAS u32x2*)qrp = w1; *(GAS u32x2*)(qrp + 16) = w2;
                         }
                     } break;
                     case M_UKV: {
-                        if (pn < 2) { const int c = pn * 256 + ct; store8((bf16_t*)(ws + WS_KMLA) + (size_t)row * 768 + (c >> 6) * 96 + (c & 63), a0, a1); }
-                        else store8((bf16_t*)(ws + WS_VMLA) + (size_t)row * 512 + (pn - 2) * 256 + ct, a0, a1);
+                        if (pn < 2) { const int c = pn * 256 + ct; store8((GAS bf16_t*)(wsg + WS_KMLA) + (size_t)row * 768 + (c >> 6) * 96 + (c & 63), a0, a1); }
+                        else {
+                            GAS unsigned short* vt = (GAS unsigned short*)(wsg + WS_VMLA) + (size_t)((pn - 2) * 256 + ct) * S + row;
+                            const unsigned w0 = cvtpk(a0[0], a0[1]), w1 = cvtpk(a0[2], a0[3]), w2 = cvtpk(a1[0], a1[1]), w3 = cvtpk(a1[2], a1[3]);
+                            vt[0 * (size_t)S] = (unsigned short)(w0 & 0xffffu); vt[1 * (size_t)S] = (unsigned short)(w0 >> 16);
+                            vt[2 * (size_t)S] = (unsigned short)(w1 & 0xffffu); vt[3 * (size_t)S] = (unsigned short)(w1 >> 16);
+                            vt[4 * (size_t)S] = (unsigned short)(w2 & 0xffffu); vt[5 * (size_t)S] = (unsigned short)(w2 >> 16);
+                            vt[6 * (size_t)S] = (unsigned short)(w3 & 0xffffu); vt[7 * (size_t)S] = (unsigned short)(w3 >> 16);
+                        }
                     } break;
                     case M_GATE: {
                         const int c = pn * 256 + ct;
-                        const float* bg = (const float*)(ws + WS_BG) + layer * 3072 + br * 1024 + c;
-                        const f32x4 b0 = *(const f32x4*)bg, b1 = *(const f32x4*)(bg + 4);
+                        const GAS float* bg = (const GAS float*)(wsg + WS_BG) + layer * 3072 + br * 1024 + c;
+                        const f32x4 b0 = *(const GAS f32x4*)bg, b1 = *(const GAS f32x4*)(bg + 4);
                         f32x4 g0, g1;
 #pragma unroll
                         for (int e = 0; e < 4; ++e) { g0[e] = __builtin_amdgcn_rcpf(1.f + __builtin_amdgcn_exp2f(-(a0[e] + b0[e]) * LOG2E)); g1[e] = __builtin_amdgcn_rcpf(1.f + __builtin_amdgcn_exp2f(-(a1[e] + b1[e]) * LOG2E)); }
-                        store8((bf16_t*)(ws + WS_T) + (size_t)row * 1024 + c, g0, g1);
+                        store8((GAS bf16_t*)(wsg + WS_T) + (size_t)row * 1024 + c, g0, g1);
                     } break;
                     case M_Z: {
                         const int c = pn * 256 + ct;
-                        const u32x4 t = *(const u32x4*)((bf16_t*)(ws + WS_T) + (size_t)row * 1024 + c);
-                        bf16_t* yp = (bf16_t*)(ws + WS_YB) + (size_t)row * 1024 + c;
+                        const u32x4 t = *(const GAS u32x4*)((GAS bf16_t*)(wsg + WS_T) + (size_t)row * 1024 + c);
+                        GAS bf16_t* yp = (GAS bf16_t*)(wsg + WS_YB) + (size_t)row * 1024 + c;
                         f32x4 y0 = {0.f, 0.f, 0.f, 0.f}, y1 = {0.f, 0.f, 0.f, 0.f};
-                        if (br > 0) { const u32x4 yo = *(const u32x4*)yp;
+                        if (br > 0) { const u32x4 yo = *(const GAS u32x4*)yp;
                             y0 = (f32x4){bf_lo(yo.x), bf_hi(yo.x), bf_lo(yo.y), bf_hi(yo.y)}; y1 = (f32x4){bf_lo(yo.z), bf_hi(yo.z), bf_lo(yo.w), bf_hi(yo.w)}; }
                         y0 += a0 * (f32x4){bf_lo(t.x), bf_hi(t.x), bf_lo(t.y), bf_hi(t.y)};
                         y1 += a1 * (f32x4){bf_lo(t.z), bf_hi(t.z), bf_lo(t.w), bf_hi(t.w)};
@@ -331,22 +340,22 @@
                     } break;
                     case M_RES: {
                         const int c = pn * 256 + ct;
-                        const f32x4 x0 = *(const f32x4*)(resid + (size_t)row * 1024 + c) + a0, x1 = *(const f32x4*)(resid + (size_t)row * 1024 + c + 4) + a1;
-                        *(f32x4*)(X + (size_t)row * 1024 + c) = x0; *(f32x4*)(X + (size_t)row * 1024 + c + 4) = x1;
-                        store8((bf16_t*)(ws + WS_XB) + (size_t)row * 1024 + c, x0, x1);
+                        const f32x4 x0 = *(const GAS f32x4*)(resid + (size_t)row * 1024 + c) + a0, x1 = *(const GAS f32x4*)(resid + (size_t)row * 1024 + c + 4) + a1;
+                        *(GAS f32x4*)(X + (size_t)row * 1024 + c) = x0; *(GAS f32x4*)(X + (size_t)row * 1024 + c + 4) = x1;
+                        store8((GAS bf16_t*)(wsg + WS_XB) + (size_t)row * 1024 + c, x0, x1);
                         ss += sq8(x0, x1);
                     } break;
                     default: {
                         f32x4 r0, r1;
 #pragma unroll
                         for (int e = 0; e < 4; ++e) { const float v0 = fmaxf(a0[e], 0.f), v1 = fmaxf(a1[e], 0.f); r0[e] = v0 * v0; r1[e] = v1 * v1; }
-                        store8((bf16_t*)(ws + WS_H) + (size_t)row * 4096 + pn * 256 + ct, r0, r1);
+                        store8((GAS bf16_t*)(wsg + WS_H) + (size_t)row * 4096 + pn * 256 + ct, r0, r1);
                     } break;
                     }
                 }
                 if (mode == M_RES || (mode == M_WIN && pn < 2)) {
                     ss += __shfl_xor(ss, 16); ss += __shfl_xor(ss, 32);
-                    if (fq == 0) atomicAdd(rs_out + row, ss);
+                    if (fq == 0) __hip_atomic_fetch_add(rs_out + row, ss, __ATOMIC_RELAXED, __HIP_MEMORY_SCOPE_AGENT);
                 }
             }
     }
@@ -356,8 +365,8 @@
 #define MFMA32(a, b, c) __builtin_amdgcn_mfma_f32_32x32x16_bf16((a), (b), (c), 0, 0, 0)
 
 template <int DQK, int DV, int MODE>
-__device__ __forceinline__ void attn_unit(LAS unsigned char* lds, const bf16_t* Q, int qpitch, const bf16_t* K, int kpitch, const bf16_t* V, int vpitch,
-                                          bf16_t* O, int opitch, int q0, int t_begin, int t_end, const float* biasrow, float sink_l2, int tid) {
+__device__ __forceinline__ void attn_unit(LAS unsigned char* lds, const GAS bf16_t* Q, int qpitch, const GAS bf16_t* K, int kpitch, const GAS bf16_t* V, int vpitch,
+                                          GAS bf16_t* O, int opitch, int q0, int t_begin, int t_end, const GAS float* biasrow, float sink_l2, int tid) {
     constexpr int KSTR = (DQK + 8) * 2, VSTR = 144, KBUF = 64 * KSTR, VBUF = DV * VSTR;
     constexpr int NKC = DQK / 8, NKCH = 64 * NKC, KIT = (NKCH + 511) / 512, VIT = DV / 64, NC = DQK / 16, NDB = DV / 32;
     constexpr int OFF_K = 0, OFF_V = 2 * KBUF, OFF_BIAS = 2 * KBUF + 2 * VBUF;
@@ -368,13 +377,13 @@
     if (MODE == 1) { if (tid < 128) biasl[tid] = biasrow[tid]; }
     bf16x8 qr[NC];
 #pragma unroll
-    for (int c = 0; c < NC; ++c) qr[c] = *(const bf16x8*)(Q + (size_t)(R0 + r) * qpitch + 16 * c + 8 * h);
+    for (int c = 0; c < NC; ++c) qr[c] = *(const GAS bf16x8*)(Q + (size_t)(R0 + r) * qpitch + 16 * c + 8 * h);
     u32x4 kst[KIT], vst[VIT];
     const int vpos = (lane & ~15) | (((lane >> 2) & 1) << 3) | (((lane >> 3) & 1) << 2) | (lane & 3);
 #define ATT_LOAD(t) do { \
         _Pragma("unroll") for (int i_ = 0; i_ < KIT; ++i_) { const int c_ = tid + 512 * i_; if (c_ < NKCH) { const int row_ = c_ / NKC, col_ = c_ % NKC; \
-            kst[i_] = *(const u32x4*)(K + (size_t)(64 * (t) + row_) * kpitch + col_ * 8); } } \
-        _Pragma("unroll") for (int i_ = 0; i_ < VIT; ++i_) vst[i_] = *(const u32x4*)(V + (size_t)(64 * (t) + lane) * vpitch + (w + 8 * i_) * 8); } while (0)
+            kst[i_] = *(const GAS u32x4*)(K + (size_t)(64 * (t) + row_) * kpitch + col_ * 8); } } \
+        _Pragma("unroll") for (int i_ = 0; i_ < VIT; ++i_) vst[i_] = *(const GAS u32x4*)(V + (size_t)(64 * (t) + lane) * vpitch + (w + 8 * i_) * 8); } while (0)
 #define ATT_STORE(buf) do { \
         _Pragma("unroll") for (int i_ = 0; i_ < KIT; ++i_) { const int c_ = tid + 512 * i_; if (c_ < NKCH) { const int row_ = c_ / NKC, col_ = c_ % NKC; \
             *(LAS u32x4*)(lds + OFF_K + (buf) * KBUF + row_ * KSTR + col_ * 16) = kst[i_]; } } \
@@ -464,13 +473,13 @@
     }
     lrun += __shfl_xor(lrun, 32);
     const float inv = 1.f / lrun;
-    bf16_t* orow = O + (size_t)(R0 + r) * opitch;
+    GAS bf16_t* orow = O + (size_t)(R0 + r) * opitch;
 #pragma unroll
     for (int db = 0; db < NDB; ++db)
 #pragma unroll
         for (int g = 0; g < 4; ++g) {
             u32x2 wv; wv.x = cvtpk(o[db][4 * g + 0] * inv, o[db][4 * g + 1] * inv); wv.y = cvtpk(o[db][4 * g + 2] * inv, o[db][4 * g + 3] * inv);
-            *(u32x2*)(orow + 32 * db + 8 * g + 4 * h) = wv;
+            *(GAS u32x2*)(orow + 32 * db + 8 * g + 4 * h) = wv;
         }
 #undef ATT_LOAD
 #undef ATT_STORE
@@ -479,18 +488,23 @@
 constexpr float ATT_THR = 8.0f;
 __device__ __forceinline__ float max3f(float a, float b, float c) { return __builtin_fmaxf(__builtin_fmaxf(a, b), c); }
 template <int DQK>
-__device__ __forceinline__ void att_qk(f32x16& s0, f32x16& s1, const LAS unsigned char* kp, const bf16x8 (&qr)[DQK / 16], const f32x16& negm) {
+__device__ __forceinline__ void att_qk(f32x16& s0, f32x16& s1, const LAS unsigned char* kp, const bf16x8 (&qr)[DQK / 16]) {
     constexpr int NC = DQK / 16, KSTR = (DQK + 8) * 2;
+    f32x16 z;
+#pragma unroll
+    for (int i = 0; i < 16; ++i) z[i] = 0.f;
 #pragma unroll
     for (int c = 0; c < NC; ++c) {
         const bf16x8 k0 = *(const LAS bf16x8*)(kp + c * 32);
         const bf16x8 k1 = *(const LAS bf16x8*)(kp + 32 * KSTR + c * 32);
-        if (c == 0) { s0 = MFMA32(k0, qr[0], negm); s1 = MFMA32(k1, qr[0], negm); }
+        if (c == 0) { s0 = MFMA32(k0, qr[0], z); s1 = MFMA32(k1, qr[0], z); }
         else { s0 = MFMA32(k0, qr[c], s0); s1 = MFMA32(k1, qr[c], s1); }
     }
 }
 template <int MODE>
-__device__ __forceinline__ void att_pre(f32x16& s0, f32x16& s1, f32x16 (&o)[2], f32x16& negm, float& mhat, float& lrun, bool& first, int t, int R0, int qa, int h, const LAS float* biasl) {
+__device__ __forceinline__ void att_pre(f32x16& s0, f32x16& s1, f32x16 (&o)[2], float& mhat, float& lrun, bool& first, int t, int R0, int qa, int h, const LAS float* biasl) {
+#pragma unroll
+    for (int i = 0; i < 16; ++i) { s0[i] -= mhat; s1[i] -= mhat; }
     if (MODE == 0) {
         if (64 * t + 63 > R0) {
 #pragma unroll
@@ -513,45 +527,10 @@
         mhat += dl;
 #pragma unroll
         for (int i = 0; i < 16; ++i) { s0[i] -= dl; s1[i] -= dl; }
-#pragma unroll
-        for (int i = 0; i < 16; ++i) negm[i] = -mhat;
         if (!first) { const float f = __builtin_amdgcn_exp2f(-dl); lrun *= f;
 #pragma unroll
             for (int i = 0; i < 16; ++i) { o[0][i] *= f; o[1][i] *= f; } }
         first = false;
-    }
-}
-__device__ __forceinline__ void att_post(f32x16& s0, f32x16& s1, float& lrun, bf16x8 (&pa)[4]) {
-    float ls = 0.f;
-#pragma unroll
-    for (int i = 0; i < 16; ++i) { s0[i] = __builtin_amdgcn_exp2f(s0[i]); s1[i] = __builtin_amdgcn_exp2f(s1[i]); ls += s0[i] + s1[i]; }
-    lrun += ls;
-#pragma unroll
-    for (int s = 0; s < 2; ++s) {
-        u32x4 pk; pk.x = cvtpk(s0[8 * s + 0], s0[8 * s + 1]); pk.y = cvtpk(s0[8 * s + 2], s0[8 * s + 3]); pk.z = cvtpk(s0[8 * s + 4], s0[8 * s + 5]); pk.w = cvtpk(s0[8 * s + 6], s0[8 * s + 7]);
-        pa[s] = __builtin_bit_cast(bf16x8, pk);
-        u32x4 pq; pq.x = cvtpk(s1[8 * s + 0], s1[8 * s + 1]); pq.y = cvtpk(s1[8 * s + 2], s1[8 * s + 3]); pq.z = cvtpk(s1[8 * s + 4], s1[8 * s + 5]); pq.w = cvtpk(s1[8 * s + 6], s1[8 * s + 7]);
-        pa[2 + s] = __builtin_bit_cast(bf16x8, pq);
-    }
-}
-__device__ __forceinline__ void att_pv(f32x16 (&o)[2], const bf16x8 (&pa)[4], const LAS unsigned char* vp) {
-#pragma unroll
-    for (int db = 0; db < 2; ++db)
-#pragma unroll
-        for (int s = 0; s < 4; ++s) {
-            const bf16x8 vf = *(const LAS bf16x8*)(vp + db * 32 * 144 + s * 32);
-            o[db] = MFMA32(vf, pa[s], o[db]);
-        }
-}
-template <int DQK, int C_LO, int C_HI>
-__device__ __forceinline__ void att_qk_part(f32x16& s0, f32x16& s1, const LAS unsigned char* kp, const bf16x8 (&qr)[DQK / 16], const f32x16& negm) {
-    constexpr int KSTR = (DQK + 8) * 2;
-#pragma unroll
-    for (int c = C_LO; c < C_HI; ++c) {
-        const bf16x8 k0 = *(const LAS bf16x8*)(kp + c * 32);
-        const bf16x8 k1 = *(const LAS bf16x8*)(kp + 32 * KSTR + c * 32);
-        if (c == 0) { s0 = MFMA32(k0, qr[0], negm); s1 = MFMA32(k1, qr[0], negm); }
-        else { s0 = MFMA32(k0, qr[c], s0); s1 = MFMA32(k1, qr[c], s1); }
     }
 }
 __device__ __forceinline__ void att_post_half(f32x16& s, float& lrun, bf16x8& pa0, bf16x8& pa1) {
@@ -564,18 +543,18 @@
     u32x4 pq; pq.x = cvtpk(s[8], s[9]); pq.y = cvtpk(s[10], s[11]); pq.z = cvtpk(s[12], s[13]); pq.w = cvtpk(s[14], s[15]);
     pa1 = __builtin_bit_cast(bf16x8, pq);
 }
-template <int S_LO>
-__device__ __forceinline__ void att_pv_half(f32x16 (&o)[2], const bf16x8& pa0, const bf16x8& pa1, const LAS unsigned char* vp) {
-#pragma unroll
-    for (int db = 0; db < 2; ++db) {
-        const bf16x8 v0 = *(const LAS bf16x8*)(vp + db * 32 * 144 + S_LO * 32);
-        const bf16x8 v1 = *(const LAS bf16x8*)(vp + db * 32 * 144 + (S_LO + 1) * 32);
-        o[db] = MFMA32(v0, pa0, o[db]); o[db] = MFMA32(v1, pa1, o[db]);
-    }
-}
-template <int DQK, int MODE>
-__device__ __forceinline__ void attn_unit_pipe(LAS unsigned char* lds, const bf16_t* Q, int qpitch, const bf16_t* K, int kpitch, const bf16_t* V, int vpitch,
-                                               bf16_t* O, int opitch, int q0, int t_begin, int t_end, const float* biasrow, float sink_l2, int tid_in) {
+__device__ __forceinline__ void att_pv(f32x16 (&o)[2], const bf16x8 (&pa)[4], const LAS unsigned char* vp) {
+#pragma unroll
+    for (int db = 0; db < 2; ++db)
+#pragma unroll
+        for (int s = 0; s < 4; ++s) {
+            const bf16x8 vf = *(const LAS bf16x8*)(vp + db * 32 * 144 + s * 32);
+            o[db] = MFMA32(vf, pa[s], o[db]);
+        }
+}
+template <int DQK, int MODE, bool VT>
+__device__ __forceinline__ void attn_unit_pipe(LAS unsigned char* lds, const GAS bf16_t* Q, int qpitch, const GAS bf16_t* K, int kpitch, const GAS bf16_t* V, int vpitch,
+                                               GAS bf16_t* O, int opitch, int q0, int t_begin, int t_end, const GAS float* biasrow, float sink_l2, int tid_in) {
     int tid = tid_in; asm volatile("" : "+v"(tid));
     constexpr int DV = 64, KSTR = (DQK + 8) * 2, VSTR = 144, KBUF = 64 * KSTR, VBUF = DV * VSTR;
     constexpr int NKC = DQK / 8, NKCH = 64 * NKC, KIT = (NKCH + 511) / 512, NC = DQK / 16;
@@ -586,77 +565,109 @@
     if (MODE == 1) { if (tid < 128) biasl[tid] = biasrow[tid]; }
     bf16x8 qr[NC];
 #pragma unroll
-    for (int c = 0; c < NC; ++c) qr[c] = *(const bf16x8*)(Q + (size_t)(R0 + r) * qpitch + 16 * c + 8 * h);
-    u32x4 kst[KIT], vst;
+    for (int c = 0; c < NC; ++c) qr[c] = *(const GAS bf16x8*)(Q + (size_t)(R0 + r) * qpitch + 16 * c + 8 * h);
+    u32x4 kstA[KIT], vstA, kstB[KIT], vstB;
     const int vpos = (lane & ~15) | (((lane >> 2) & 1) << 3) | (((lane >> 3) & 1) << 2) | (lane & 3);
-#define ATP_LOADK(t) do { \
+#define ATP_LOADK(KST, t) do { \
         _Pragma("unroll") for (int i_ = 0; i_ < KIT; ++i_) { const int c_ = tid + 512 * i_; if (c_ < NKCH) { const int row_ = c_ / NKC, col_ = c_ % NKC; \
-            kst[i_] = *(const u32x4*)(K + (size_t)(64 * (t) + row_) * kpitch + col_ * 8); } } } while (0)
-#define ATP_LOADV(t) do { vst = *(const u32x4*)(V + (size_t)(64 * (t) + lane) * vpitch + w * 8); } while (0)
-#define ATP_STOREK(buf) do { \
+            KST[i_] = *(const GAS u32x4*)(K + (size_t)(64 * (t) + row_) * kpitch + col_ * 8); } } } while (0)
+#define ATP_LOADV(VST, t) do { if (VT) VST = *(const GAS u32x4*)(V + (size_t)(tid >> 3) * vpitch + 64 * (t) + (tid & 7) * 8); \
+        else VST = *(const GAS u32x4*)(V + (size_t)(64 * (t) + lane) * vpitch + w * 8); } while (0)
+#define ATP_STOREK(KST, buf) do { \
         _Pragma("unroll") for (int i_ = 0; i_ < KIT; ++i_) { const int c_ = tid + 512 * i_; if (c_ < NKCH) { const int row_ = c_ / NKC, col_ = c_ % NKC; \
-            *(LAS u32x4*)(lds + OFF_K + (buf) * KBUF + row_ * KSTR + col_ * 16) = kst[i_]; } } } while (0)
-#define ATP_STOREV(buf) do { LAS unsigned short* vd_ = (LAS unsigned short*)(lds + OFF_V + (buf) * VBUF + (w * 8) * VSTR + vpos * 2); \
-            vd_[0 * (VSTR / 2)] = (unsigned short)(vst.x & 0xffffu); vd_[1 * (VSTR / 2)] = (unsigned short)(vst.x >> 16); \
-            vd_[2 * (VSTR / 2)] = (unsigned short)(vst.y & 0xffffu); vd_[3 * (VSTR / 2)] = (unsigned short)(vst.y >> 16); \
-            vd_[4 * (VSTR / 2)] = (unsigned short)(vst.z & 0xffffu); vd_[5 * (VSTR / 2)] = (unsigned short)(vst.z >> 16); \
-            vd_[6 * (VSTR / 2)] = (unsigned short)(vst.w & 0xffffu); vd_[7 * (VSTR / 2)] = (unsigned short)(vst.w >> 16); } while (0)
+            *(LAS u32x4*)(lds + OFF_K + (buf) * KBUF + row_ * KSTR + col_ * 16) = KST[i_]; } } } while (0)
+#define ATP_STOREV(VST, buf) do { if (VT) { LAS unsigned char* vt_ = lds + OFF_V + (buf) * VBUF + (tid >> 3) * VSTR + (16 * ((tid & 7) >> 1) + 4 * (tid & 1)) * 2; \
+            u32x2 lo_, hi_; lo_.x = VST.x; lo_.y = VST.y; hi_.x = VST.z; hi_.y = VST.w; *(LAS u32x2*)vt_ = lo_; *(LAS u32x2*)(vt_ + 16) = hi_; } else { \
+            LAS unsigned short* vd_ = (LAS unsigned short*)(lds + OFF_V + (buf) * VBUF + (w * 8) * VSTR + vpos * 2); \
+            vd_[0 * (VSTR / 2)] = (unsigned short)(VST.x & 0xffffu); vd_[1 * (VSTR / 2)] = (unsigned short)(VST.x >> 16); \
+            vd_[2 * (VSTR / 2)] = (unsigned short)(VST.y & 0xffffu); vd_[3 * (VSTR / 2)] = (unsigned short)(VST.y >> 16); \
+            vd_[4 * (VSTR / 2)] = (unsigned short)(VST.z & 0xffffu); vd_[5 * (VSTR / 2)] = (unsigned short)(VST.z >> 16); \
+            vd_[6 * (VSTR / 2)] = (unsigned short)(VST.w & 0xffffu); vd_[7 * (VSTR / 2)] = (unsigned short)(VST.w >> 16); } } while (0)
 #define ATP_SKIP(t) ((MODE == 0) ? (64 * (t) > R0 + 31) : ((MODE == 1) ? ((64 * (t) > R0 + 31) || (64 * (t) + 63 < R0 - 127)) : false))
 
     float mhat = (MODE == 1) ? sink_l2 : 0.f;
     float lrun = (MODE == 1 && h == 0) ? 1.f : 0.f;
     bool first = (MODE != 1);
-    f32x16 o[2], negm, sA0, sA1, sB0, sB1; bf16x8 pa[4];
-#pragma unroll
-    for (int i = 0; i < 16; ++i) { o[0][i] = 0.f; o[1][i] = 0.f; negm[i] = -mhat; sA0[i] = 0.f; sA1[i] = 0.f; sB0[i] = 0.f; sB1[i] = 0.f; }
+    f32x16 o[2], sA0, sA1, sB0, sB1; bf16x8 pa[4];
+#pragma unroll
+    for (int i = 0; i < 16; ++i) { o[0][i] = 0.f; o[1][i] = 0.f; sA0[i] = 0.f; sA1[i] = 0.f; sB0[i] = 0.f; sB1[i] = 0.f; }
     const LAS unsigned char* kbase = lds + OFF_K + r * KSTR + h * 16;
     const LAS unsigned char* vbase = lds + OFF_V + r * VSTR + h * 16;
 
-    ATP_LOADK(t_begin); ATP_LOADV(t_begin); ATP_STOREK(0); ATP_STOREV(0);
-    if (t_begin + 1 < t_end) { ATP_LOADK(t_begin + 1); ATP_STOREK(1); }
+    ATP_LOADK(kstA, t_begin); ATP_LOADV(vstA, t_begin);
+    if (t_begin + 1 < t_end) ATP_LOADK(kstB, t_begin + 1);
+    ATP_STOREK(kstA, 0); ATP_STOREV(vstA, 0);
+    if (t_begin + 1 < t_end) ATP_STOREK(kstB, 1);
+    if (t_begin + 2 < t_end) ATP_LOADK(kstA, t_begin + 2);
+    if (t_begin + 1 < t_end) ATP_LOADV(vstA, t_begin + 1);
     __syncthreads();
-    if (!ATP_SKIP(t_begin)) att_qk<DQK>(sA0, sA1, kbase, qr, negm);
+    if (!ATP_SKIP(t_begin)) att_qk<DQK>(sA0, sA1, kbase, qr);
     __syncthreads();
-#define ATP_ITER_FAST(C0, C1, N0, N1, T) do { \
+#define ATP_KF(c, hf) (*(const LAS bf16x8*)(kpn_ + (hf) * 32 * KSTR + (c) * 32))
+#define ATP_VF(db, s_) (*(const LAS bf16x8*)(vpc_ + (db) * 32 * 144 + (s_) * 32))
+#define ATP_SB() __builtin_amdgcn_sched_barrier(0)
+#define ATP_ITER_FAST(C0, C1, N0, N1, KCUR, VCUR, KNXT, VNXT, T) do { \
         const int t_ = (T); const int sc_ = (t_ - t_begin) & 1; \
-        ATP_LOADK(t_ + 2); ATP_LOADV(t_ + 1); \
         const LAS unsigned char* kpn_ = kbase + (sc_ ^ 1) * KBUF; const LAS unsigned char* vpc_ = vbase + sc_ * VBUF; \
-        att_pre<2>(C0, C1, o, negm, mhat, lrun, first, t_, R0, qa, h, biasl); \
-        __builtin_amdgcn_sched_barrier(0); \
-        att_qk_part<DQK, 0, NC>(N0, N1, kpn_, qr, negm); att_post_half(C0, lrun, pa[0], pa[1]); \
-        __builtin_amdgcn_sched_barrier(0); \
-        att_pv_half<0>(o, pa[0], pa[1], vpc_); att_post_half(C1, lrun, pa[2], pa[3]); \
-        __builtin_amdgcn_sched_barrier(0); \
-        att_pv_half<2>(o, pa[2], pa[3], vpc_); \
-        ATP_STOREK(sc_); ATP_STOREV(sc_ ^ 1); \
-        __syncthreads(); } while (0)
-#define ATP_ITER_GEN(C0, C1, N0, N1, T) do { \
-        const int t_ = (T); const bool m1_ = (t_ + 1 < t_end), m2_ = (t_ + 2 < t_end); \
-        if (m2_) ATP_LOADK(t_ + 2); if (m1_) ATP_LOADV(t_ + 1); \
+          \
+        const bf16x8 ka0_ = ATP_KF(0, 0), kb0_ = ATP_KF(0, 1), ka1_ = ATP_KF(1, 0), kb1_ = ATP_KF(1, 1), ka2_ = ATP_KF(2, 0), kb2_ = ATP_KF(2, 1); \
+        ATP_LOADK(KNXT, t_ + 3); ATP_LOADV(VNXT, t_ + 2); \
+        att_pre<2>(C0, C1, o, mhat, lrun, first, t_, R0, qa, h, biasl); \
+        ATP_SB(); \
+          \
+        const bf16x8 ka3_ = ATP_KF(3, 0), kb3_ = ATP_KF(3, 1), ka4_ = ATP_KF(4, 0), kb4_ = ATP_KF(4, 1), ka5_ = ATP_KF(5, 0), kb5_ = ATP_KF(5, 1); \
+        { f32x16 z_; _Pragma("unroll") for (int i_ = 0; i_ < 16; ++i_) z_[i_] = 0.f; N0 = MFMA32(ka0_, qr[0], z_); N1 = MFMA32(kb0_, qr[0], z_); } \
+        N0 = MFMA32(ka1_, qr[1], N0); N1 = MFMA32(kb1_, qr[1], N1); \
+        N0 = MFMA32(ka2_, qr[2], N0); N1 = MFMA32(kb2_, qr[2], N1); \
+        att_post_half(C0, lrun, pa[0], pa[1]); \
+        ATP_SB(); \
+          \
+        const bf16x8 v00_ = ATP_VF(0, 0), v01_ = ATP_VF(0, 1), v10_ = ATP_VF(1, 0), v11_ = ATP_VF(1, 1); \
+        const bf16x8 v02_ = ATP_VF(0, 2), v03_ = ATP_VF(0, 3), v12_ = ATP_VF(1, 2), v13_ = ATP_VF(1, 3); \
+        N0 = MFMA32(ka3_, qr[3], N0); N1 = MFMA32(kb3_, qr[3], N1); \
+        N0 = MFMA32(ka4_, qr[4], N0); N1 = MFMA32(kb4_, qr[4], N1); \
+        N0 = MFMA32(ka5_, qr[5], N0); N1 = MFMA32(kb5_, qr[5], N1); \
+        o[0] = MFMA32(v00_, pa[0], o[0]); o[1] = MFMA32(v10_, pa[0], o[1]); \
+        o[0] = MFMA32(v01_, pa[1], o[0]); o[1] = MFMA32(v11_, pa[1], o[1]); \
+        att_post_half(C1, lrun, pa[2], pa[3]); \
+        ATP_SB(); \
+          \
+        o[0] = MFMA32(v02_, pa[2], o[0]); o[1] = MFMA32(v12_, pa[2], o[1]); \
+        o[0] = MFMA32(v03_, pa[3], o[0]); o[1] = MFMA32(v13_, pa[3], o[1]); \
+        ATP_STOREK(KCUR, sc_); ATP_STOREV(VCUR, sc_ ^ 1); \
+        ATP_SB(); asm volatile("s_waitcnt lgkmcnt(0)\n\ts_barrier" ::: "memory"); ATP_SB(); } while (0)
+#define ATP_ITER_GEN(C0, C1, N0, N1, KCUR, VCUR, KNXT, VNXT, T) do { \
+        const int t_ = (T); const bool m1_ = (t_ + 1 < t_end), m2_ = (t_ + 2 < t_end), m3_ = (t_ + 3 < t_end); \
+        if (m3_) ATP_LOADK(KNXT, t_ + 3); if (m2_) ATP_LOADV(VNXT, t_ + 2); \
         const bool sk_ = ATP_SKIP(t_), skn_ = !m1_ || ATP_SKIP(t_ + 1); \
         const int sc_ = (t_ - t_begin) & 1; \
         const LAS unsigned char* kpn_ = kbase + (sc_ ^ 1) * KBUF; const LAS unsigned char* vpc_ = vbase + sc_ * VBUF; \
-        if (!sk_) att_pre<MODE>(C0, C1, o, negm, mhat, lrun, first, t_, R0, qa, h, biasl); \
-        if (!skn_) att_qk<DQK>(N0, N1, kpn_, qr, negm); \
-        if (!sk_) { att_post(C0, C1, lrun, pa); att_pv(o, pa, vpc_); } \
-        if (m2_) ATP_STOREK(sc_); if (m1_) ATP_STOREV(sc_ ^ 1); \
-        __syncthreads(); } while (0)
+        if (!sk_) att_pre<MODE>(C0, C1, o, mhat, lrun, first, t_, R0, qa, h, biasl); \
+        if (!skn_) att_qk<DQK>(N0, N1, kpn_, qr); \
+        if (!sk_) { att_post_half(C0, lrun, pa[0], pa[1]); att_post_half(C1, lrun, pa[2], pa[3]); att_pv(o, pa, vpc_); } \
+        if (m2_) ATP_STOREK(KCUR, sc_); if (m1_) ATP_STOREV(VCUR, sc_ ^ 1); \
+        ATP_SB(); asm volatile("s_waitcnt lgkmcnt(0)\n\ts_barrier" ::: "memory"); ATP_SB(); } while (0)
     int t = t_begin;
     if (MODE == 0) {
         const int n_fast = (q0 >> 6) - 1;
-        for (; t + 1 < n_fast; t += 2) { ATP_ITER_FAST(sA0, sA1, sB0, sB1, t); ATP_ITER_FAST(sB0, sB1, sA0, sA1, t + 1); }
-    }
-    for (; t < t_end; ++t) { ATP_ITER_GEN(sA0, sA1, sB0, sB1, t); sA0 = sB0; sA1 = sB1; }
+        for (; t + 1 < n_fast; t += 2) { ATP_ITER_FAST(sA0, sA1, sB0, sB1, kstA, vstA, kstB, vstB, t); ATP_ITER_FAST(sB0, sB1, sA0, sA1, kstB, vstB, kstA, vstA, t + 1); }
+    }
+    for (; t < t_end; ++t) {
+        ATP_ITER_GEN(sA0, sA1, sB0, sB1, kstA, vstA, kstB, vstB, t);
+        sA0 = sB0; sA1 = sB1; vstA = vstB;
+#pragma unroll
+        for (int i_ = 0; i_ < KIT; ++i_) kstA[i_] = kstB[i_];
+    }
 
     { auto rr = __builtin_amdgcn_permlane32_swap(__float_as_uint(lrun), __float_as_uint(lrun), false, false); lrun = __uint_as_float(rr[0]) + __uint_as_float(rr[1]); }
     const float inv = 1.f / lrun;
-    bf16_t* orow = O + (size_t)(R0 + r) * opitch;
+    GAS bf16_t* orow = O + (size_t)(R0 + r) * opitch;
 #pragma unroll
     for (int db = 0; db < 2; ++db)
 #pragma unroll
         for (int g = 0; g < 4; ++g) {
             u32x2 wv; wv.x = cvtpk(o[db][4 * g + 0] * inv, o[db][4 * g + 1] * inv); wv.y = cvtpk(o[db][4 * g + 2] * inv, o[db][4 * g + 3] * inv);
-            *(u32x2*)(orow + 32 * db + 8 * g + 4 * h) = wv;
+            *(GAS u32x2*)(orow + 32 * db + 8 * g + 4 * h) = wv;
         }
 #undef ATP_LOADK
 #undef ATP_LOADV
@@ -665,6 +676,9 @@
 #undef ATP_SKIP
 #undef ATP_ITER_FAST
 #undef ATP_ITER_GEN
+#undef ATP_KF
+#undef ATP_VF
+#undef ATP_SB
 }
 
 __device__ __forceinline__ int map_col(int kind, int off, int n) {
@@ -867,24 +881,25 @@
         unsigned char* ws = ws_k; asm volatile("" : "+s"(ws));
         if (k == 4) {
             int tidv = threadIdx.x; asm volatile("" : "+v"(tidv));
-            bf16_t* QMLA = (bf16_t*)(ws + WS_QMLA); bf16_t* KMLA = (bf16_t*)(ws + WS_KMLA); bf16_t* VMLA = (bf16_t*)(ws + WS_VMLA); bf16_t* OMLA = (bf16_t*)(ws + WS_OMLA);
+            GAS unsigned char* wsg = (GAS unsigned char*)ws;
+            GAS bf16_t* QMLA = (GAS bf16_t*)(wsg + WS_QMLA); GAS bf16_t* KMLA = (GAS bf16_t*)(wsg + WS_KMLA); GAS bf16_t* VMLA = (GAS bf16_t*)(wsg + WS_VMLA); GAS bf16_t* OMLA = (GAS bf16_t*)(wsg + WS_OMLA);
             for (int u = bid; u < 256; u += G) {
                 const int hh = u & 7, j = u >> 3;
                 for (int kk = 0; kk < 2; ++kk) {
                     const int qb = kk == 0 ? 63 - j : j;
-                    attn_unit_pipe<96, 0>(lds, QMLA + hh * 96, 768, KMLA + hh * 96, 768, VMLA + hh * 64, 512, OMLA + hh * 64, 512, 256 * qb, 0, 4 * (qb + 1), nullptr, 0.f, tidv);
+                    attn_unit_pipe<96, 0, true>(lds, QMLA + hh * 96, 768, KMLA + hh * 96, 768, VMLA + (size_t)(hh * 64) * S, S, OMLA + hh * 64, 512, 256 * qb, 0, 4 * (qb + 1), nullptr, 0.f, tidv);
                 }
             }
             tidv = threadIdx.x; asm volatile("" : "+v"(tidv));
-            bf16_t* QS = (bf16_t*)(ws + WS_QS); bf16_t* KS = (bf16_t*)(ws + WS_KS); bf16_t* VS = (bf16_t*)(ws + WS_VS);
-            const float* BIAS = (const float*)(ws + WS_BIAS); const float* SK = (const float*)(ws + WS_SINK);
+            GAS bf16_t* QS = (GAS bf16_t*)(wsg + WS_QS); GAS bf16_t* KS = (GAS bf16_t*)(wsg + WS_KS); GAS bf16_t* VS = (GAS bf16_t*)(wsg + WS_VS);
+            const GAS float* BIAS = (const GAS float*)(wsg + WS_BIAS); const GAS float* SK = (const GAS float*)(wsg + WS_SINK);
             for (int u = bid; u < 512; u += G) {
                 const int hh = u >> 6, qb = u & 63, g = hh >> 2;
                 const int tb = 4 * qb - 2 < 0 ? 0 : 4 * qb - 2;
                 attn_unit<64, 64, 1>(lds, QS + hh * 64, 512, KS + g * 64, 128, VS + g * 64, 128, QS + hh * 64, 512, 256 * qb, tb, 4 * qb + 4, BIAS + hh * 128, SK[l * 8 + hh], tidv);
             }
             tidv = threadIdx.x; asm volatile("" : "+v"(tidv));
-            bf16_t* QM = (bf16_t*)(ws + WS_QM); bf16_t* KMEM = (bf16_t*)(ws + WS_KMEM); bf16_t* VMEM = (bf16_t*)(ws + WS_VMEM);
+            GAS bf16_t* QM = (GAS bf16_t*)(wsg + WS_QM); GAS bf16_t* KMEM = (GAS bf16_t*)(wsg + WS_KMEM); GAS bf16_t* VMEM = (GAS bf16_t*)(wsg + WS_VMEM);
             for (int u = bid; u < 256; u += G) {
                 const int hh = u >> 6, qb = u & 63;
                 attn_unit<128, 128, 2>(lds, QM + hh * 128, 512, KMEM + hh * 128, 512, VMEM + hh * 128, 512, QM + hh * 128, 512, 256 * qb, 0, 4, nullptr, 0.f, tidv);
```

Measured after the change: 2.329 ms. 4.0% less time.
